# Kernel tuning notes

Hardware: AMD Instinct MI355X
Metric: run time of the kernel (lower is better)

## Reference

```python
"""Hybrid diffusion / flow-matching backbone: DEPTH layers of one shared trunk over a context prefix and latent tokens.
Inputs: x (BATCH, SEQ, D_MODEL) noisy latent tokens on a GRID_W-wide grid; c (BATCH, D_MODEL) conditioning vector;
ctx (BATCH, CTX_LEN, D_MODEL) context tokens; c_ctx (D_MODEL,) learned context modulation vector; per-layer weights stacked on a leading DEPTH axis.
Output: (BATCH, SEQ, D_MODEL) latent stream after the final RMSNorm.
Each layer: adaLN-modulated RMSNorm -> single combined input projection -> four parallel mixers
(FNet 2-D DFT groups, differential attention with 2-D axial rotary, Conformer conv module, multi-scale pooling)
-> per-branch projection to D_MODEL -> per-channel sigmoid-gated sum -> output projection -> gated residual;
then adaLN-modulated RMSNorm -> gated MLP with depthwise conv (ConvGLU) -> gated residual.
Context tokens use the same weights, modulated by c_ctx, and read only context tokens.
"""
import math
import jax
import jax.numpy as jnp
from jax import lax

D_MODEL = 1024
BATCH = 2
SEQ = 8192
DEPTH = 2

GRID_W = 64
CTX_LEN = 256
EPS = 1e-6
F32 = jnp.float32

F_GROUPS = 4
F_GROUP_DIM = D_MODEL // 16
F_WIDTH = F_GROUPS * F_GROUP_DIM
DA_HEADS = 4
DA_QK_DIM = D_MODEL // 16
DA_V_DIM = 2 * DA_QK_DIM
DA_QK_WIDTH = DA_HEADS * 2 * DA_QK_DIM
DA_WIDTH = DA_HEADS * DA_V_DIM
ATT_SCALE = DA_QK_DIM ** -0.5
QBLOCK = 128
ROPE_BASE = 10000.0
CV_WIDTH = D_MODEL // 4
CONV_TAPS = 31
POOL_WINDOWS = (2, 4, 8, 16)
P_GROUP_DIM = D_MODEL // 16
P_WIDTH = len(POOL_WINDOWS) * P_GROUP_DIM
N_BRANCH = 4
D_FF = ((8 * D_MODEL // 3 + 127) // 128) * 128
FFN_TAPS = 3

OFF_F = 0
OFF_Q = OFF_F + F_WIDTH
OFF_K = OFF_Q + DA_QK_WIDTH
OFF_V = OFF_K + DA_QK_WIDTH
OFF_C = OFF_V + DA_WIDTH
OFF_P = OFF_C + 2 * CV_WIDTH
OFF_G = OFF_P + P_WIDTH
IN_WIDTH = OFF_G + N_BRANCH * D_MODEL


def rmsnorm(x, g):
    xf = x.astype(F32)
    y = xf * lax.rsqrt(jnp.mean(xf * xf, axis=-1, keepdims=True) + EPS)
    return (y * g.astype(F32)).astype(x.dtype)


def layernorm(x, g, b):
    xf = x.astype(F32)
    mu = jnp.mean(xf, axis=-1, keepdims=True)
    var = jnp.mean(jnp.square(xf - mu), axis=-1, keepdims=True)
    return ((xf - mu) * lax.rsqrt(var + EPS) * g.astype(F32) + b.astype(F32)).astype(x.dtype)


def dwconv(x, w, b):
    taps = w.shape[0]
    pad = (taps - 1) // 2
    y = lax.conv_general_dilated(x, w[:, None, :].astype(x.dtype), (1,), [(pad, taps - 1 - pad)],
                                 dimension_numbers=('NWC', 'WIO', 'NWC'),
                                 feature_group_count=x.shape[-1])
    return y + b


def axial_tables(rows, dtype):
    nf = DA_QK_DIM // 4
    inv = ROPE_BASE ** (-jnp.arange(nf, dtype=F32) / nf)
    r = jnp.repeat(jnp.arange(rows, dtype=F32), GRID_W)
    col = jnp.tile(jnp.arange(GRID_W, dtype=F32), rows)
    ar = r[:, None] * inv
    ac = col[:, None] * inv
    sh = (rows * GRID_W, 1, 1, nf)
    return (jnp.cos(ar).reshape(sh).astype(dtype), jnp.sin(ar).reshape(sh).astype(dtype),
            jnp.cos(ac).reshape(sh).astype(dtype), jnp.sin(ac).reshape(sh).astype(dtype))


def rot_half(x, cos, sin):
    m = x.shape[-1] // 2
    x1, x2 = x[..., :m], x[..., m:]
    return jnp.concatenate([x1 * cos - x2 * sin, x2 * cos + x1 * sin], axis=-1)


def axial_rope(x, rope):
    cos_r, sin_r, cos_c, sin_c = rope
    n = x.shape[-1] // 2
    return jnp.concatenate([rot_half(x[..., :n], cos_r, sin_r), rot_half(x[..., n:], cos_c, sin_c)], axis=-1)


def diff_attention(q, k, v, lam):
    b, lq = q.shape[0], q.shape[1]
    nb = lq // QBLOCK
    qb = (q * ATT_SCALE).reshape(b, nb, QBLOCK, DA_HEADS, 2, DA_QK_DIM).swapaxes(0, 1)

    def block(qi):
        s = jnp.einsum('bqhmd,bkhmd->bhmqk', qi, k).astype(F32)
        pr = jax.nn.softmax(s, axis=-1)
        w = pr[:, :, 0] - lam * pr[:, :, 1]
        return jnp.einsum('bhqk,bkhd->bqhd', w.astype(v.dtype), v)

    o = lax.map(block, qb)
    return o.swapaxes(0, 1).reshape(b, lq, DA_HEADS, DA_V_DIM)


def fourier_mix(u):
    b, l, _ = u.shape
    ug = u.astype(F32).reshape(b, l, F_GROUPS, F_GROUP_DIM)
    y = jnp.real(jnp.fft.fft2(ug, axes=(1, 3), norm='ortho'))
    return y.reshape(b, l, F_WIDTH).astype(u.dtype)


def conformer_conv(u, dw_w, dw_b, ln_g, ln_b):
    a, gt = jnp.split(u, 2, axis=-1)
    z = a * jax.nn.sigmoid(gt)
    z = dwconv(z, dw_w, dw_b)
    z = layernorm(z, ln_g, ln_b)
    return jax.nn.silu(z)


def multiscale_pool(u, pool_w, pool_scale):
    b, l, _ = u.shape
    uf = u.astype(F32)
    csum = jnp.concatenate([jnp.zeros((b, 1, P_WIDTH), F32), jnp.cumsum(uf, axis=1)], axis=1)
    t = jnp.arange(l)
    means = []
    for g, win in enumerate(POOL_WINDOWS):
        lo = jnp.clip(t - win // 2, 0, l - 1)
        hi = jnp.clip(t + win - win // 2 - 1, 0, l - 1)
        cs = csum[..., g * P_GROUP_DIM:(g + 1) * P_GROUP_DIM]
        cnt = (hi - lo + 1).astype(F32)[None, :, None]
        means.append((cs[:, hi + 1] - cs[:, lo]) / cnt)
    d = (jnp.concatenate(means, axis=-1) - uf).astype(u.dtype)
    d = d.reshape(b, l, len(POOL_WINDOWS), P_GROUP_DIM)
    y = jnp.einsum('blgc,gcd->blgd', d, pool_w).reshape(b, l, P_WIDTH)
    return y * pool_scale


def token_mixer(p, k_ctx, v_ctx, rope, lam, lam_init, subln_g, conv_dw_w, conv_dw_b, conv_ln_g, conv_ln_b,
                pool_w, pool_scale, wo_f, wo_a, wo_c, wo_p, w_out):
    b, l, _ = p.shape
    u_f = p[..., OFF_F:OFF_Q]
    q = p[..., OFF_Q:OFF_K].reshape(b, l, DA_HEADS, 2, DA_QK_DIM)
    k = p[..., OFF_K:OFF_V].reshape(b, l, DA_HEADS, 2, DA_QK_DIM)
    v = p[..., OFF_V:OFF_C].reshape(b, l, DA_HEADS, DA_V_DIM)
    u_c = p[..., OFF_C:OFF_P]
    u_p = p[..., OFF_P:OFF_G]
    gates = jax.nn.sigmoid(p[..., OFF_G:].astype(F32)).astype(p.dtype).reshape(b, l, N_BRANCH, D_MODEL)
    if rope is None:
        keys, vals = k, v
    else:
        q = axial_rope(q, rope)
        keys = jnp.concatenate([k_ctx, axial_rope(k, rope)], axis=1)
        vals = jnp.concatenate([v_ctx, v], axis=1)
    o_a = diff_attention(q, keys, vals, lam)
    o_a = (rmsnorm(o_a, subln_g) * (1.0 - lam_init)).reshape(b, l, DA_WIDTH)
    y = (gates[:, :, 0] * (fourier_mix(u_f) @ wo_f)
         + gates[:, :, 1] * (o_a @ wo_a)
         + gates[:, :, 2] * (conformer_conv(u_c, conv_dw_w, conv_dw_b, conv_ln_g, conv_ln_b) @ wo_c)
         + gates[:, :, 3] * (multiscale_pool(u_p, pool_w, pool_scale) @ wo_p))
    return y @ w_out


def conv_ffn(h, w_up, dw_w, dw_b, w_down):
    val, gt = jnp.split(h @ w_up, 2, axis=-1)
    gt = jax.nn.gelu(dwconv(gt, dw_w, dw_b), approximate=False)
    return (val * gt) @ w_down


def setup_inputs(seed: int = 0) -> dict:
    key = jax.random.key(seed)
    ks = jax.random.split(key, 30)

    def nrm(i, shape, s):
        return jax.random.normal(ks[i], shape, F32) * s

    L, D = DEPTH, D_MODEL
    return {
        "x": nrm(0, (BATCH, SEQ, D), 1.0),
        "c": nrm(1, (BATCH, D), 1.0),
        "ctx": nrm(2, (BATCH, CTX_LEN, D), 1.0),
        "c_ctx": nrm(3, (D,), 1.0),
        "norm1_g": 1.0 + nrm(4, (L, D), 0.02),
        "norm2_g": 1.0 + nrm(5, (L, D), 0.02),
        "ada_w": nrm(6, (L, D, 6 * D), 0.5 * D ** -0.5),
        "ada_b": nrm(7, (L, 6 * D), 0.02),
        "w_in": nrm(8, (L, D, IN_WIDTH), D ** -0.5),
        "lam_q1": nrm(9, (L, DA_QK_DIM), 0.1),
        "lam_k1": nrm(10, (L, DA_QK_DIM), 0.1),
        "lam_q2": nrm(11, (L, DA_QK_DIM), 0.1),
        "lam_k2": nrm(12, (L, DA_QK_DIM), 0.1),
        "subln_g": 1.0 + nrm(13, (L, DA_V_DIM), 0.02),
        "conv_dw_w": nrm(14, (L, CONV_TAPS, CV_WIDTH), CONV_TAPS ** -0.5),
        "conv_dw_b": nrm(15, (L, CV_WIDTH), 0.02),
        "conv_ln_g": 1.0 + nrm(16, (L, CV_WIDTH), 0.02),
        "conv_ln_b": nrm(17, (L, CV_WIDTH), 0.02),
        "pool_w": nrm(18, (L, len(POOL_WINDOWS), P_GROUP_DIM, P_GROUP_DIM), P_GROUP_DIM ** -0.5),
        "pool_scale": 1.0 + nrm(19, (L, P_WIDTH), 0.02),
        "wo_f": nrm(20, (L, F_WIDTH, D), F_WIDTH ** -0.5),
        "wo_a": nrm(21, (L, DA_WIDTH, D), DA_WIDTH ** -0.5),
        "wo_c": nrm(22, (L, CV_WIDTH, D), CV_WIDTH ** -0.5),
        "wo_p": nrm(23, (L, P_WIDTH, D), P_WIDTH ** -0.5),
        "w_out": nrm(24, (L, D, D), D ** -0.5),
        "w_up": nrm(25, (L, D, 2 * D_FF), D ** -0.5),
        "ffn_dw_w": nrm(26, (L, FFN_TAPS, D_FF), FFN_TAPS ** -0.5),
        "ffn_dw_b": nrm(27, (L, D_FF), 0.02),
        "w_down": nrm(28, (L, D_FF, D), D_FF ** -0.5),
        "final_g": 1.0 + nrm(29, (D,), 0.02),
    }


def reference(x, c, ctx, c_ctx, norm1_g, norm2_g, ada_w, ada_b, w_in, lam_q1, lam_k1, lam_q2, lam_k2,
              subln_g, conv_dw_w, conv_dw_b, conv_ln_g, conv_ln_b, pool_w, pool_scale, wo_f, wo_a, wo_c,
              wo_p, w_out, w_up, ffn_dw_w, ffn_dw_b, w_down, final_g):
    b = x.shape[0]
    n_ctx = ctx.shape[1]
    rows = x.shape[1] // GRID_W
    rope = axial_tables(rows, x.dtype)
    for l in range(DEPTH):
        last = l == DEPTH - 1
        lam_init = 0.8 - 0.6 * math.exp(-0.3 * l)
        lam = (jnp.exp(jnp.sum(lam_q1[l].astype(F32) * lam_k1[l].astype(F32)))
               - jnp.exp(jnp.sum(lam_q2[l].astype(F32) * lam_k2[l].astype(F32))) + lam_init)
        mod_x = (jax.nn.silu(c) @ ada_w[l] + ada_b[l])[:, None, :]
        mod_c = (jax.nn.silu(c_ctx) @ ada_w[l] + ada_b[l])[None, None, :]
        sh1, sc1, g1, sh2, sc2, g2 = jnp.split(mod_x, 6, axis=-1)
        csh1, csc1, cg1, csh2, csc2, cg2 = jnp.split(mod_c, 6, axis=-1)

        hc = rmsnorm(ctx, norm1_g[l]) * (1.0 + csc1) + csh1
        if last:
            kv_c = hc @ w_in[l][:, OFF_K:OFF_C]
        else:
            pc = hc @ w_in[l]
            kv_c = pc[..., OFF_K:OFF_C]
        k_c = kv_c[..., :DA_QK_WIDTH].reshape(b, n_ctx, DA_HEADS, 2, DA_QK_DIM)
        v_c = kv_c[..., DA_QK_WIDTH:].reshape(b, n_ctx, DA_HEADS, DA_V_DIM)

        hx = rmsnorm(x, norm1_g[l]) * (1.0 + sc1) + sh1
        x = x + g1 * token_mixer(hx @ w_in[l], k_c, v_c, rope, lam, lam_init, subln_g[l], conv_dw_w[l],
                                 conv_dw_b[l], conv_ln_g[l], conv_ln_b[l], pool_w[l], pool_scale[l],
                                 wo_f[l], wo_a[l], wo_c[l], wo_p[l], w_out[l])
        hx2 = rmsnorm(x, norm2_g[l]) * (1.0 + sc2) + sh2
        x = x + g2 * conv_ffn(hx2, w_up[l], ffn_dw_w[l], ffn_dw_b[l], w_down[l])

        if not last:
            ctx = ctx + cg1 * token_mixer(pc, None, None, None, lam, lam_init, subln_g[l], conv_dw_w[l],
                                          conv_dw_b[l], conv_ln_g[l], conv_ln_b[l], pool_w[l], pool_scale[l],
                                          wo_f[l], wo_a[l], wo_c[l], wo_p[l], w_out[l])
            hc2 = rmsnorm(ctx, norm2_g[l]) * (1.0 + csc2) + csh2
            ctx = ctx + cg2 * conv_ffn(hc2, w_up[l], ffn_dw_w[l], ffn_dw_b[l], w_down[l])
    return rmsnorm(x, final_g)
```

## Files before the change

kernel.hip:

```cpp
#include <hip/hip_runtime.h>
#include <cstdio>
#include <cstdint>

#define LAS __attribute__((address_space(3)))
#define GAS __attribute__((address_space(1)))
typedef unsigned short bf16_t;
typedef short bf16x8 __attribute__((ext_vector_type(8)));
typedef short s16x4 __attribute__((ext_vector_type(4)));
typedef float f32x2 __attribute__((ext_vector_type(2)));
typedef float f32x4 __attribute__((ext_vector_type(4)));
typedef float f32x16 __attribute__((ext_vector_type(16)));
typedef unsigned u32x2 __attribute__((ext_vector_type(2)));
typedef unsigned u32x4 __attribute__((ext_vector_type(4)));

#ifndef MK_N_LAUNCHES
#define MK_N_LAUNCHES 1
#endif

constexpr int DM = 1024, SEQ = 8192, NBATCH = 2, CTXL = 256;
constexpr int ML = NBATCH * SEQ;
constexpr int MC = NBATCH * CTXL;
constexpr int MT = ML + MC;
constexpr int NIN = 6656, DFF = 2816, KCAT = 1280;
constexpr int KVL = CTXL + SEQ;
constexpr float EPS = 1e-6f;

constexpr size_t MiB = 1u << 20;
constexpr size_t WS_CTL = 0, CTL_ZERO_BYTES = 1 * MiB;
constexpr size_t WS_MOD = 1 * MiB;
constexpr size_t WS_ROPE = WS_MOD + 2 * 3 * 6144 * 4;
constexpr size_t WS_TW = WS_ROPE + 192 * 32 * 4;
constexpr size_t WS_XC = 2 * MiB;
constexpr size_t WS_WA = 4 * MiB;
constexpr size_t WS_WCAT = 17 * MiB;
constexpr size_t WS_WOUT = WS_WCAT + (size_t)1024 * 1280 * 2;
constexpr size_t WS_WUPG = WS_WOUT + (size_t)1024 * 1024 * 2;
constexpr size_t WS_WUPV = WS_WUPG + (size_t)2816 * 1024 * 2;
constexpr size_t WS_WDN = WS_WUPV + (size_t)2816 * 1024 * 2;
constexpr size_t WS_HX = 38 * MiB;
constexpr size_t WS_FA = WS_HX;
constexpr size_t WS_Q = 71 * MiB;
constexpr size_t WS_K = WS_Q + (size_t)MT * 512 * 2;
constexpr size_t WS_V = WS_K + (size_t)MT * 512 * 2;
constexpr size_t WS_Y = 71 * MiB;
constexpr size_t WS_G = 121 * MiB;
constexpr size_t WS_ACAT = 187 * MiB;
constexpr size_t WS_UF = 229 * MiB;
constexpr size_t WS_ZG = WS_UF + (size_t)MT * 256 * 2;
constexpr size_t WS_UP = WS_ZG + (size_t)MT * 256 * 2;
constexpr size_t WS_GT = 71 * MiB;
constexpr size_t WS_H = 162 * MiB;
constexpr size_t WS_END = 256 * MiB;
static_assert(WS_TW + 8192 * 8 <= WS_XC && WS_WDN + (size_t)1024 * 2816 * 2 <= WS_HX && WS_V + (size_t)MT * 512 * 2 <= WS_G && WS_G + (size_t)MT * 4096 <= WS_ACAT, "ws map 1");
static_assert(WS_ACAT + (size_t)MT * 1280 * 2 <= WS_UF && WS_UP + (size_t)MT * 256 * 2 <= WS_END && WS_GT + (size_t)MT * 2816 * 2 <= WS_H && WS_H + (size_t)MT * 2816 * 2 <= WS_END, "ws map 2");
static_assert(WS_HX + (size_t)MT * 1024 * 2 <= WS_Q && (size_t)2 * 4 * 128 * 64 * 64 * 8 <= (size_t)MT * 1024 * 2, "ws map 3");
constexpr int CW_TMO = 0, CW_CODE = 1, CW_BAR = 4096;

constexpr int RING_BYTES = 131072, LDSCTL_OFF = RING_BYTES, MISC_OFF = LDSCTL_OFF + 320, LDS_BYTES = 147456;

typedef __bf16 bf16x2_t __attribute__((ext_vector_type(2)));
__device__ __forceinline__ unsigned cvt2bf(float lo, float hi) { const f32x2 v = {lo, hi}; return __builtin_bit_cast(unsigned, __builtin_convertvector(v, bf16x2_t)); }
__device__ __forceinline__ float bf2f(unsigned v) { return __uint_as_float(v << 16); }
__device__ __forceinline__ float sigm(float x) { return 1.0f / (1.0f + __expf(-x)); }
__host__ __device__ __forceinline__ int in_map(int n) {
    if (n < 256) return n;
    if (n < 1280) { const int base = n < 768 ? 256 : 768, r = n - base, comp = r >> 6, p = r & 63, pp = p >> 1, e = p & 1;
        return base + comp * 64 + (pp < 16 ? 0 : 32) + (pp & 15) + 16 * e; }
    if (n < 1792) return n;
    if (n < 2304) { const int r = n - 1792; return 1792 + (r & 1) * 256 + (r >> 1); }
    return n;
}
namespace pg8 {
#define PG8_LAS __attribute__((address_space(3)))
typedef unsigned short bf16_t;
typedef short bf16x8 __attribute__((ext_vector_type(8)));
typedef float f32x4 __attribute__((ext_vector_type(4)));
typedef unsigned u32x4 __attribute__((ext_vector_type(4)));
constexpr int BM = 256, BK = 64, HALF = 128, HTB = HALF * BK * 2  , STAGE_BYTES = 8 * HTB, NXCD = 8, WGM = 8;

__host__ __device__ __forceinline__ int lds_byte(int r, int c) { const int st = (r >> 4) * 2 + (c >> 5), rr = r & 15, cc = c & 31, ob = rr * 64 + cc * 2; return st * 1024 + (ob ^ (((ob >> 9) & 1) << 5)); }
__host__ __device__ __forceinline__ void stage_rc(int b, int& R, int& C) { const int st = b / 1024, sb = b % 1024, swz = sb ^ (((sb >> 9) & 1) << 5); R = (st >> 1) * 16 + swz / 64; C = (st & 1) * 32 + (swz % 64) / 2; }
__host__ __device__ __forceinline__ int perm32(int rho) { const int n = rho >> 4, i = rho & 15; return 8 * (i >> 2) + 4 * n + (i & 3); }

struct Unit { int pm, pn; };
struct Gemm { const bf16_t* A; const bf16_t* Bt; int M, N, K; };

struct StaticOrder {
    int nM, nN, nwg, G, c;
    __host__ __device__ void init(int M, int N, int G_, int c_) { nM = M / BM; nN = N / BM; nwg = nM * nN; G = G_; c = c_; }
    __host__ __device__ bool next(int i, Unit& u) const {
        const long L = (long)i * G + c; if (L >= nwg) return false;
        int wgid = (int)L; { const int q = nwg / NXCD, r = nwg % NXCD, xcd = wgid % NXCD, off = wgid / NXCD; wgid = (xcd < r ? xcd * (q + 1) : r * (q + 1) + (xcd - r) * q) + off; }
        const int nig = WGM * nN, gid = wgid / nig, fm = gid * WGM, gsz = (nM - fm) < WGM ? (nM - fm) : WGM;
        u.pm = fm + ((wgid % nig) % gsz); u.pn = (wgid % nig) / gsz; return true;
    }
    __device__ __forceinline__ void a_ready(const Unit&) const {}
    __device__ __forceinline__ void done(const Unit&) const {}
};
__device__ __forceinline__ unsigned cvt_pk_bf16(float lo, float hi) { return cvt2bf(lo, hi); }
typedef float f32x2 __attribute__((ext_vector_type(2)));
__device__ __forceinline__ f32x2 gelu_pk(f32x2 v) {
    const f32x2 av = __builtin_elementwise_abs(v), d = av * 0.2316418882f + 1.0f;
    f32x2 t; t.x = __builtin_amdgcn_rcpf(d.x); t.y = __builtin_amdgcn_rcpf(d.y);
    f32x2 q = t * 0.5307027145f + (-0.7265760135f); q = q * t + 0.7107068705f; q = q * t + (-0.142248368f); q = q * t + 0.127414796f; q = q * t;
    const f32x2 s = (v * v) * (-0.72134752044f);
    f32x2 e; e.x = __builtin_amdgcn_exp2f(s.x); e.y = __builtin_amdgcn_exp2f(s.y);
    const f32x2 m = v * (q * e), r = v - m;
    f32x2 o; o.x = v.x < 0.f ? m.x : r.x; o.y = v.y < 0.f ? m.y : r.y; return o;
}

typedef unsigned u32x2 __attribute__((ext_vector_type(2)));
__device__ __forceinline__ u32x4 pack8(const f32x4 a, const f32x4 b) { u32x4 w; w.x = cvt_pk_bf16(a[0], a[1]); w.y = cvt_pk_bf16(a[2], a[3]); w.z = cvt_pk_bf16(b[0], b[1]); w.w = cvt_pk_bf16(b[2], b[3]); return w; }

struct EpiIn {
    static constexpr bool PERM = true, AFTER_DRAIN = false, RESCALE = false;
    bf16_t *UF, *ZG, *UP, *Q, *K, *V; unsigned char* G; const float* rope;
    __device__ __forceinline__ void operator()(const f32x4 (&acc)[2][2][4][2], const Unit& u, int wr, int wc, int fr, int fq) const {
        const int pm = u.pm, pn = u.pn; const bool lat = pm < 64; const int R0 = pm * 256;
        const int kv0 = lat ? ((pm >> 5) * 8448 + 256 + ((pm & 31) << 8)) : ((pm - 64) * 8448);
        const int rl = wr * 64 + fr, cl = wc * 32 + 8 * fq;
        if (pn == 0 || pn == 9) {
            bf16_t* dst = (pn == 0 ? UF : UP);
#pragma unroll
            for (int ai = 0; ai < 2; ++ai)
#pragma unroll
                for (int m = 0; m < 4; ++m) { const int rr = ai * 128 + m * 16 + rl;
#pragma unroll
                    for (int bj = 0; bj < 2; ++bj) *(u32x4*)(dst + (size_t)(R0 + rr) * 256 + bj * 128 + cl) = pack8(acc[ai][bj][m][0], acc[ai][bj][m][1]); }
        } else if (pn <= 4) {
            const bool isq = pn <= 2; bf16_t* dst = isq ? Q : K; const int rowbase = isq ? R0 : kv0, colbase = (isq ? pn - 1 : pn - 3) * 256; const float sc = isq ? 0.125f : 1.0f;
#pragma unroll
            for (int ai = 0; ai < 2; ++ai)
#pragma unroll
                for (int m = 0; m < 4; ++m) { const int rr = ai * 128 + m * 16 + rl;
                    f32x4 cs = {1.f, 1.f, 1.f, 1.f}, sn = {0.f, 0.f, 0.f, 0.f};
                    if (lat) { const int t = (R0 & 8191) + rr; const int pos = (wc & 1) ? 128 + (t & 63) : (t >> 6);
                        cs = *(const f32x4*)(rope + pos * 32 + 4 * fq); sn = *(const f32x4*)(rope + pos * 32 + 16 + 4 * fq); }
                    cs = cs * sc; sn = sn * sc;
#pragma unroll
                    for (int bj = 0; bj < 2; ++bj) { const f32x4 a = acc[ai][bj][m][0], b = acc[ai][bj][m][1]; f32x4 oa, ob;
                        oa[0] = a[0] * cs[0] - a[1] * sn[0]; oa[1] = a[1] * cs[0] + a[0] * sn[0]; oa[2] = a[2] * cs[1] - a[3] * sn[1]; oa[3] = a[3] * cs[1] + a[2] * sn[1];
                        ob[0] = b[0] * cs[2] - b[1] * sn[2]; ob[1] = b[1] * cs[2] + b[0] * sn[2]; ob[2] = b[2] * cs[3] - b[3] * sn[3]; ob[3] = b[3] * cs[3] + b[2] * sn[3];
                        *(u32x4*)(dst + (size_t)(rowbase + rr) * 512 + colbase + bj * 128 + cl) = pack8(oa, ob); } }
        } else if (pn <= 6) {
#pragma unroll
            for (int ai = 0; ai < 2; ++ai)
#pragma unroll
                for (int m = 0; m < 4; ++m) { const int rr = ai * 128 + m * 16 + rl;
#pragma unroll
                    for (int bj = 0; bj < 2; ++bj) *(u32x4*)(V + (size_t)(kv0 + rr) * 512 + (pn - 5) * 256 + bj * 128 + cl) = pack8(acc[ai][bj][m][0], acc[ai][bj][m][1]); }
        } else if (pn <= 8) {
#pragma unroll
            for (int ai = 0; ai < 2; ++ai)
#pragma unroll
                for (int m = 0; m < 4; ++m) { const int rr = ai * 128 + m * 16 + rl;
#pragma unroll
                    for (int bj = 0; bj < 2; ++bj) { const f32x4 a = acc[ai][bj][m][0], b = acc[ai][bj][m][1];
                        u32x2 w; w.x = cvt_pk_bf16(a[0] * sigm(a[1]), a[2] * sigm(a[3])); w.y = cvt_pk_bf16(b[0] * sigm(b[1]), b[2] * sigm(b[3]));
                        *(u32x2*)(ZG + (size_t)(R0 + rr) * 256 + (pn - 7) * 128 + bj * 64 + (cl >> 1)) = w; } }
        } else {
#pragma unroll
            for (int ai = 0; ai < 2; ++ai)
#pragma unroll
                for (int m = 0; m < 4; ++m) { const int rr = ai * 128 + m * 16 + rl;
#pragma unroll
                    for (int bj = 0; bj < 2; ++bj) { u32x2 w;
#pragma unroll
                        for (int n = 0; n < 2; ++n) { const f32x4 a = acc[ai][bj][m][n]; unsigned q = 0;
#pragma unroll
                            for (int j = 0; j < 4; ++j) { float s = sigm(a[j]) * 255.0f + 0.5f; s = s < 1.0f ? 1.0f : s; q |= ((unsigned)s) << (8 * j); }
                            if (n == 0) w.x = q; else w.y = q; }
                        *(u32x2*)(G + (size_t)(R0 + rr) * 4096 + (pn - 10) * 256 + bj * 128 + cl) = w; } }
        }
    }
};

struct EpiBf {
    static constexpr bool PERM = true, AFTER_DRAIN = false, RESCALE = false;
    bf16_t* O; int ldc;
    __device__ __forceinline__ void operator()(const f32x4 (&acc)[2][2][4][2], const Unit& u, int wr, int wc, int fr, int fq) const {
        const int row0 = u.pm * 256 + wr * 64 + fr, col0 = u.pn * 256 + wc * 32 + 8 * fq;
#pragma unroll
        for (int ai = 0; ai < 2; ++ai)
#pragma unroll
            for (int m = 0; m < 4; ++m)
#pragma unroll
                for (int bj = 0; bj < 2; ++bj) *(u32x4*)(O + (size_t)(row0 + ai * 128 + m * 16) * ldc + col0 + bj * 128) = pack8(acc[ai][bj][m][0], acc[ai][bj][m][1]);
    }
};

struct EpiRes {
    static constexpr bool PERM = false, AFTER_DRAIN = false, RESCALE = false;
    const float* base_lat; const float* base_ctx; float* out_lat; float* out_ctx; const float* mod; int goff;
    __device__ __forceinline__ void operator()(const f32x4 (&acc)[2][2][4][2], const Unit& u, int wr, int wc, int fr, int fq) const {
        const int pm = u.pm; const bool lat = pm < 64; const int mrow = lat ? (pm >> 5) : 2;
        const float* base = lat ? base_lat + (size_t)pm * 256 * 1024 : base_ctx + (size_t)(pm - 64) * 256 * 1024;
        float* out = lat ? out_lat + (size_t)pm * 256 * 1024 : out_ctx + (size_t)(pm - 64) * 256 * 1024;
        const int col0 = u.pn * 256 + wc * 32 + 4 * fq;
        f32x4 gv[2][2];
#pragma unroll
        for (int bj = 0; bj < 2; ++bj)
#pragma unroll
            for (int n = 0; n < 2; ++n) gv[bj][n] = *(const f32x4*)(mod + mrow * 6144 + goff + col0 + bj * 128 + n * 16);
#pragma unroll
        for (int ai = 0; ai < 2; ++ai)
#pragma unroll
            for (int m = 0; m < 4; ++m) { const size_t ro = (size_t)(ai * 128 + wr * 64 + m * 16 + fr) * 1024 + col0;
#pragma unroll
                for (int bj = 0; bj < 2; ++bj)
#pragma unroll
                    for (int n = 0; n < 2; ++n) { const size_t off = ro + bj * 128 + n * 16; const f32x4 b = *(const f32x4*)(base + off); *(f32x4*)(out + off) = b + gv[bj][n] * acc[ai][bj][m][n]; } }
    }
};

struct EpiVal {
    static constexpr bool PERM = true, AFTER_DRAIN = false, RESCALE = false;
    const bf16_t* GT; bf16_t* H; const float* dww; const float* dwb;
    __device__ __forceinline__ void operator()(const f32x4 (&acc)[2][2][4][2], const Unit& u, int wr, int wc, int fr, int fq) const {
        const int pm = u.pm; const bool lat = pm < 64; const int R0 = pm * 256, t0 = lat ? (R0 & 8191) : 0, L = lat ? 8192 : 256;
        const int rl = wr * 64 + fr;
#pragma unroll
        for (int bj = 0; bj < 2; ++bj) { const int col = u.pn * 256 + bj * 128 + wc * 32 + 8 * fq;
            f32x4 w0[2], w1[2], w2[2], bb[2];
#pragma unroll
            for (int n = 0; n < 2; ++n) { w0[n] = *(const f32x4*)(dww + col + 4 * n); w1[n] = *(const f32x4*)(dww + 2816 + col + 4 * n); w2[n] = *(const f32x4*)(dww + 5632 + col + 4 * n); bb[n] = *(const f32x4*)(dwb + col + 4 * n); }
#pragma unroll
            for (int ai = 0; ai < 2; ++ai)
#pragma unroll
                for (int m = 0; m < 4; ++m) { const int rr = ai * 128 + m * 16 + rl, t = t0 + rr; const bf16_t* gp = GT + (size_t)(R0 + rr) * 2816 + col;
                    u32x4 gm = {0u, 0u, 0u, 0u}, gq = {0u, 0u, 0u, 0u}; const u32x4 g0 = *(const u32x4*)gp;
                    if (t > 0) gm = *(const u32x4*)(gp - 2816);
                    if (t < L - 1) gq = *(const u32x4*)(gp + 2816);
                    f32x4 o[2];
#pragma unroll
                    for (int n = 0; n < 2; ++n) { f32x4 c;
#pragma unroll
                        for (int j = 0; j < 4; ++j) { const int e = 4 * n + j; const unsigned wm = gm[e >> 1], wz = g0[e >> 1], wp = gq[e >> 1];
                            const float xm = (e & 1) ? __uint_as_float(wm & 0xffff0000u) : __uint_as_float(wm << 16), xz = (e & 1) ? __uint_as_float(wz & 0xffff0000u) : __uint_as_float(wz << 16),
                                        xp = (e & 1) ? __uint_as_float(wp & 0xffff0000u) : __uint_as_float(wp << 16);
                            c[j] = w0[n][j] * xm + w1[n][j] * xz + w2[n][j] * xp + bb[n][j]; }
                        const f32x2 ga = gelu_pk((f32x2){c[0], c[1]}), gb = gelu_pk((f32x2){c[2], c[3]});
                        const f32x4 v = acc[ai][bj][m][n]; o[n] = (f32x4){v[0] * ga.x, v[1] * ga.y, v[2] * gb.x, v[3] * gb.y}; }
                    *(u32x4*)(H + (size_t)(R0 + rr) * 2816 + col) = pack8(o[0], o[1]); }
        }
    }
};

struct EpiBranch {
    static constexpr bool PERM = true, AFTER_DRAIN = false, RESCALE = true;
    const unsigned char* G; bf16_t* Y;
    __device__ __forceinline__ void rescale(f32x4 (&acc)[2][2][4][2], const Unit& u, int t, int wr, int wc, int fr, int fq) const {
        const int bp = (t == 4) ? 0 : (t == 12) ? 1 : 2;
        const __amdgpu_buffer_rsrc_t rs = __builtin_amdgcn_make_buffer_rsrc((void*)G, 0, MT * 4096, 0x00020000);
        const int voff = (u.pm * 256 + wr * 64 + fr) * 4096 + u.pn * 256 + wc * 32 + 8 * fq;
#pragma unroll
        for (int ai = 0; ai < 2; ++ai)
#pragma unroll
            for (int m = 0; m < 4; ++m) {
#pragma unroll
                for (int bj = 0; bj < 2; ++bj) { const int so = (ai * 128 + m * 16) * 4096 + bj * 128 + bp * 1024;
                    const u32x2 p = __builtin_bit_cast(u32x2, __builtin_amdgcn_raw_buffer_load_b64(rs, voff, so, 0)), q = __builtin_bit_cast(u32x2, __builtin_amdgcn_raw_buffer_load_b64(rs, voff, so + 1024, 0));
#pragma unroll
                    for (int n = 0; n < 2; ++n) { const unsigned pw = n ? p.y : p.x, qw = n ? q.y : q.x;
#pragma unroll
                        for (int j = 0; j < 4; ++j) acc[ai][bj][m][n][j] *= (float)((pw >> (8 * j)) & 255u) * __builtin_amdgcn_rcpf((float)((qw >> (8 * j)) & 255u)); } }
                asm volatile("" ::: "memory"); }
    }
    __device__ __forceinline__ void operator()(const f32x4 (&acc)[2][2][4][2], const Unit& u, int wr, int wc, int fr, int fq) const {
        const int row0 = u.pm * 256 + wr * 64 + fr, col0 = u.pn * 256 + wc * 32 + 8 * fq;
#pragma unroll
        for (int ai = 0; ai < 2; ++ai)
#pragma unroll
            for (int m = 0; m < 4; ++m)
#pragma unroll
                for (int bj = 0; bj < 2; ++bj) { const size_t r = (size_t)(row0 + ai * 128 + m * 16); const u32x2 p = *(const u32x2*)(G + r * 4096 + 3072 + col0 + bj * 128);
                    f32x4 o[2];
#pragma unroll
                    for (int n = 0; n < 2; ++n) { const unsigned pw = n ? p.y : p.x;
#pragma unroll
                        for (int j = 0; j < 4; ++j) o[n][j] = acc[ai][bj][m][n][j] * ((float)((pw >> (8 * j)) & 255u) * (1.0f / 255.0f)); }
                    *(u32x4*)(Y + r * 1024 + col0 + bj * 128) = pack8(o[0], o[1]); }
    }
};

template <class Epi, class Sched, bool ALIGN_EPI = false, bool SP2 = false>
__device__ __forceinline__ void gemm_phase(PG8_LAS unsigned char* lds, const Gemm g, const Sched& S, const Epi& E, const int tid) {
    const int wid = __builtin_amdgcn_readfirstlane(tid >> 6), lane = tid & 63, wr = wid >> 2, wc = wid & 3, fr = lane & 15, fq = lane >> 4;
    const int K = g.K, nt = K / BK;
    unsigned voffA[2], voffB[2];
#pragma unroll
    for (int i = 0; i < 2; ++i) { int R, C; stage_rc(tid * 16 + i * 8192, R, C); const int Rb = Epi::PERM ? ((R & ~31) + perm32(R & 31)) : R;
        voffA[i] = (unsigned)(R * K + C) * 2u; voffB[i] = (unsigned)(Rb * K + C) * 2u; }
    const size_t kstep = (size_t)(BK * 2);
    const size_t hstep = (size_t)HALF * K * 2;
    const size_t tstep = 2 * hstep;
    const unsigned ldsw = (unsigned)wid * 1024u;
    const int aoff = lds_byte(wr * 64 + fr, fq * 8), boff = lds_byte(wc * 32 + fr, fq * 8);
#define PG8_SA(b, h) (((b) * 2 + (h)) * HTB)
#define PG8_SB(b, h) ((4 + (b) * 2 + (h)) * HTB)
#define PG8_STAGE(bufoff, gbase, voff) do { _Pragma("unroll") for (int _i = 0; _i < 2; ++_i) \
        __builtin_amdgcn_global_load_lds((const unsigned*)((const char*)(gbase) + (voff)[_i]), (PG8_LAS unsigned*)(lds + (bufoff) + ldsw + _i * 8192), 16, 0, 0); } while (0)
#define PG8_LDA(dst, b, h) do { _Pragma("unroll") for (int m = 0; m < 4; ++m) _Pragma("unroll") for (int k = 0; k < 2; ++k) dst[m][k] = *(const PG8_LAS bf16x8*)(lds + PG8_SA(b, h) + aoff + m * 2048 + k * 1024); } while (0)
#define PG8_LDB(dst, b, h) do { _Pragma("unroll") for (int n = 0; n < 2; ++n) _Pragma("unroll") for (int k = 0; k < 2; ++k) dst[n][k] = *(const PG8_LAS bf16x8*)(lds + PG8_SB(b, h) + boff + n * 2048 + k * 1024); } while (0)
#define PG8_MMA(ai, bj, At, Bt) do { __builtin_amdgcn_s_setprio(1); _Pragma("unroll") for (int m = 0; m < 4; ++m) _Pragma("unroll") for (int n = 0; n < 2; ++n) _Pragma("unroll") for (int k = 0; k < 2; ++k) \
        acc[ai][bj][m][n] = __builtin_amdgcn_mfma_f32_16x16x32_bf16(Bt[n][k], At[m][k], acc[ai][bj][m][n], 0, 0, 0); __builtin_amdgcn_s_setprio(0); } while (0)
#define PG8_WAIT_V(n) asm volatile("s_waitcnt vmcnt(" #n ")" ::: "memory")
#define PG8_WAIT_L(n) asm volatile("s_waitcnt lgkmcnt(" #n ")" ::: "memory")
#define PG8_BAR __builtin_amdgcn_s_barrier()
#define PG8_SCHED __builtin_amdgcn_sched_barrier(0)
    Unit cur, nxt; int ui = 0;
    if (!S.next(0, cur)) return;
    f32x4 acc[2][2][4][2];
#pragma unroll
    for (int a = 0; a < 2; ++a)
#pragma unroll
        for (int b = 0; b < 2; ++b)
#pragma unroll
            for (int m = 0; m < 4; ++m)
#pragma unroll
                for (int n = 0; n < 2; ++n) acc[a][b][m][n] = (f32x4){0.f, 0.f, 0.f, 0.f};
    bf16x8 At[4][2], B0[2][2], B1[2][2];
    const char* cA = (const char*)g.A + (size_t)cur.pm * tstep; const char* cB = (const char*)g.Bt + (size_t)cur.pn * tstep;
    S.a_ready(cur);
    if constexpr (SP2) {
        PG8_STAGE(PG8_SB(0, 0), cB, voffB); PG8_STAGE(PG8_SB(0, 1), cB + hstep, voffB); PG8_STAGE(PG8_SA(0, 0), cA, voffA); PG8_STAGE(PG8_SA(0, 1), cA + hstep, voffA);
        if (wr == 1) PG8_BAR;
        PG8_WAIT_V(2); PG8_BAR;
        PG8_STAGE(PG8_SB(1, 0), cB + kstep, voffB); PG8_STAGE(PG8_SA(1, 0), cA + kstep, voffA); PG8_STAGE(PG8_SB(1, 1), cB + hstep + kstep, voffB);
        PG8_WAIT_V(6); PG8_BAR;
    } else {
        PG8_STAGE(PG8_SB(0, 0), cB, voffB); PG8_STAGE(PG8_SA(0, 0), cA, voffA); PG8_STAGE(PG8_SB(0, 1), cB + hstep, voffB); PG8_STAGE(PG8_SA(0, 1), cA + hstep, voffA);
        if (wr == 1) PG8_BAR;
        PG8_WAIT_V(4); PG8_BAR;
        PG8_STAGE(PG8_SB(1, 0), cB + kstep, voffB); PG8_STAGE(PG8_SA(1, 0), cA + kstep, voffA); PG8_STAGE(PG8_SB(1, 1), cB + hstep + kstep, voffB);
        PG8_WAIT_V(6); PG8_BAR;
    }
    for (;;) {
        const bool has_next = S.next(ui + 1, nxt);
        const char* nA = has_next ? (const char*)g.A + (size_t)nxt.pm * tstep : cA; const char* nB = has_next ? (const char*)g.Bt + (size_t)nxt.pn * tstep : cB;
        for (int t = 0; t < nt; t += 2) {
            if constexpr (Epi::RESCALE) { if (t == 4 || t == 12 || t == 16) E.rescale(acc, cur, t, wr, wc, fr, fq); }
            const bool last = (t == nt - 2);
            const char* a1 = cA + (size_t)(t + 1) * kstep;
            const char* a2 = last ? nA : cA + (size_t)(t + 2) * kstep; const char* b2 = last ? nB : cB + (size_t)(t + 2) * kstep;
            const char* a3 = a2 + kstep; const char* b3 = b2 + kstep;
            if (last && has_next) S.a_ready(nxt);
            if constexpr (SP2) {
            PG8_LDB(B0, 0, 0); PG8_LDB(B1, 0, 1); PG8_SCHED; PG8_LDA(At, 0, 0); PG8_STAGE(PG8_SA(1, 1), a1 + hstep, voffA);
            PG8_WAIT_V(8); PG8_WAIT_L(0); PG8_BAR; PG8_MMA(0, 0, At, B0); PG8_MMA(0, 1, At, B1); PG8_BAR; PG8_SCHED;
            PG8_LDA(At, 0, 1); PG8_STAGE(PG8_SB(0, 0), b2, voffB); PG8_STAGE(PG8_SB(0, 1), b2 + hstep, voffB); PG8_STAGE(PG8_SA(0, 0), a2, voffA);
            PG8_WAIT_V(8); PG8_WAIT_L(0); PG8_BAR; PG8_MMA(1, 0, At, B0); PG8_MMA(1, 1, At, B1); PG8_BAR; PG8_SCHED;
            PG8_LDB(B0, 1, 0); PG8_LDB(B1, 1, 1); PG8_SCHED; PG8_LDA(At, 1, 0); PG8_STAGE(PG8_SA(0, 1), a2 + hstep, voffA);
            PG8_WAIT_V(8); PG8_WAIT_L(0); PG8_BAR; PG8_MMA(0, 0, At, B0); PG8_MMA(0, 1, At, B1); PG8_BAR; PG8_SCHED;
            PG8_LDA(At, 1, 1); PG8_STAGE(PG8_SB(1, 0), b3, voffB); PG8_STAGE(PG8_SB(1, 1), b3 + hstep, voffB); PG8_STAGE(PG8_SA(1, 0), a3, voffA);
            PG8_WAIT_V(8); PG8_WAIT_L(0); PG8_BAR; PG8_MMA(1, 0, At, B0); PG8_MMA(1, 1, At, B1); PG8_BAR; PG8_SCHED;
            } else {
            PG8_LDB(B0, 0, 0); PG8_SCHED; PG8_LDA(At, 0, 0); PG8_STAGE(PG8_SA(1, 1), a1 + hstep, voffA);
            PG8_WAIT_L(8); PG8_BAR; PG8_WAIT_L(0); PG8_MMA(0, 0, At, B0); PG8_BAR; PG8_SCHED;
            PG8_LDB(B1, 0, 1); PG8_STAGE(PG8_SB(0, 0), b2, voffB);
            PG8_BAR; PG8_WAIT_L(0); PG8_MMA(0, 1, At, B1); PG8_BAR;
            PG8_LDA(At, 0, 1); PG8_STAGE(PG8_SA(0, 0), a2, voffA);
            PG8_BAR; PG8_WAIT_L(0); PG8_MMA(1, 0, At, B0); PG8_BAR; PG8_SCHED;
            PG8_STAGE(PG8_SB(0, 1), b2 + hstep, voffB);
            PG8_WAIT_V(6); PG8_BAR; PG8_MMA(1, 1, At, B1); PG8_BAR;
            PG8_LDB(B0, 1, 0); PG8_SCHED; PG8_LDA(At, 1, 0); PG8_STAGE(PG8_SA(0, 1), a2 + hstep, voffA);
            PG8_WAIT_L(8); PG8_BAR; PG8_WAIT_L(0); PG8_MMA(0, 0, At, B0); PG8_BAR; PG8_SCHED;
            PG8_LDB(B1, 1, 1); PG8_STAGE(PG8_SB(1, 0), b3, voffB);
            PG8_BAR; PG8_WAIT_L(0); PG8_MMA(0, 1, At, B1); PG8_BAR;
            PG8_LDA(At, 1, 1); PG8_STAGE(PG8_SA(1, 0), a3, voffA);
            PG8_BAR; PG8_WAIT_L(0); PG8_MMA(1, 0, At, B0); PG8_BAR; PG8_SCHED;
            PG8_STAGE(PG8_SB(1, 1), b3 + hstep, voffB);
            PG8_WAIT_V(6); PG8_BAR; PG8_MMA(1, 1, At, B1); PG8_BAR;
            }
        }
        if constexpr (ALIGN_EPI) { if (wr == 0) PG8_BAR; }
        if constexpr (!Epi::AFTER_DRAIN) { E(acc, cur, wr, wc, fr, fq); S.done(cur); }
        if (!has_next) break;
#pragma unroll
        for (int a = 0; a < 2; ++a)
#pragma unroll
            for (int b = 0; b < 2; ++b)
#pragma unroll
                for (int m = 0; m < 4; ++m)
#pragma unroll
                    for (int n = 0; n < 2; ++n) acc[a][b][m][n] = (f32x4){0.f, 0.f, 0.f, 0.f};
        cur = nxt; cA = nA; cB = nB; ++ui;
        if constexpr (ALIGN_EPI) { if (wr == 1) PG8_BAR; }
    }
    PG8_WAIT_V(0);
    if constexpr (!ALIGN_EPI) { if (wr == 0) PG8_BAR; }
    PG8_BAR;
    if constexpr (Epi::AFTER_DRAIN) { E.fused(acc, cur, wr, wc, fr, fq, lds, wid, lane); S.done(cur); }
#undef PG8_SA
#undef PG8_SB
#undef PG8_STAGE
#undef PG8_LDA
#undef PG8_LDB
#undef PG8_MMA
#undef PG8_WAIT_V
#undef PG8_WAIT_L
#undef PG8_BAR
#undef PG8_SCHED
}
}
namespace att {
constexpr int NW = 8, QBLK = 32, KVBLK = 64, LDQ = 512, LDO = KCAT;
constexpr int SHM_V = 16384, SHM_K = 16384, SHM_ATTN = 2 * SHM_V + 2 * SHM_K + NW * 64 * 4;
constexpr float THR = 8.f;
#ifndef ATT_SDEPTH
#define ATT_SDEPTH 1
#endif
constexpr int SDEPTH = ATT_SDEPTH;
#define KSWZ(row, colB) ((row) * 256 + ((colB) ^ (((row) & 7) << 4)))
#define SBAR() __builtin_amdgcn_sched_barrier(0)
__device__ __forceinline__ int crow(int r, int hi) { return (r & 3) + 8 * (r >> 2) + 4 * hi; }
__device__ __forceinline__ unsigned cvtpk(float lo, float hi) { return cvt2bf(lo, hi); }

__device__ __forceinline__ void partialSM(f32x16& p0, f32x16& p1, float& m_reg, float& mn, float& alpha) {
  constexpr float C = 1.4426950408889634f;
  float pmax = p0[0];
#pragma unroll
  for (int r = 1; r < 16; ++r) pmax = fmaxf(pmax, p0[r]);
#pragma unroll
  for (int r = 0; r < 16; ++r) pmax = fmaxf(pmax, p1[r]);
  { auto rr = __builtin_amdgcn_permlane32_swap(__float_as_uint(pmax), __float_as_uint(pmax), false, false);
    pmax = fmaxf(__uint_as_float(rr[0]), __uint_as_float(rr[1])); }
  if (__builtin_expect(__all(pmax - m_reg <= THR), 1)) { mn = m_reg; alpha = 1.f; }
  else { mn = fmaxf(m_reg, pmax); alpha = __builtin_amdgcn_exp2f((m_reg - mn) * C); m_reg = mn; }
  const float mnC = -mn * C;
#pragma unroll
  for (int r = 0; r < 16; ++r) p0[r] = fmaf(p0[r], C, mnC);
#pragma unroll
  for (int r = 0; r < 16; ++r) p1[r] = fmaf(p1[r], C, mnC);
#pragma unroll
  for (int r = 0; r < 16; ++r) p0[r] = __builtin_amdgcn_exp2f(p0[r]);
}
__device__ __forceinline__ void finishSM(f32x16& p0, f32x16& p1, float alpha, float& l_reg, bf16x8& pa0, bf16x8& pa1, bf16x8& pa2, bf16x8& pa3) {
#pragma unroll
  for (int r = 0; r < 16; ++r) p1[r] = __builtin_amdgcn_exp2f(p1[r]);
  float ps = 0;
#pragma unroll
  for (int r = 0; r < 16; ++r) ps += p0[r];
#pragma unroll
  for (int r = 0; r < 16; ++r) ps += p1[r];
  { auto rr = __builtin_amdgcn_permlane32_swap(__float_as_uint(ps), __float_as_uint(ps), false, false);
    ps = __uint_as_float(rr[0]) + __uint_as_float(rr[1]); }
  l_reg = l_reg * alpha + ps;
#define PK4(P, BASE, OUT) do { unsigned a0 = cvtpk(P[BASE + 0], P[BASE + 1]), a1 = cvtpk(P[BASE + 2], P[BASE + 3]);   \
    unsigned b0 = cvtpk(P[BASE + 4], P[BASE + 5]), b1 = cvtpk(P[BASE + 6], P[BASE + 7]);                              \
    auto r0 = __builtin_amdgcn_permlane32_swap(a0, b0, false, false); auto r1 = __builtin_amdgcn_permlane32_swap(a1, b1, false, false); \
    u32x4 w = {r0[0], r1[0], r0[1], r1[1]}; OUT = *reinterpret_cast<bf16x8*>(&w); } while (0)
  PK4(p0, 0, pa0); PK4(p0, 8, pa1); PK4(p1, 0, pa2); PK4(p1, 8, pa3);
#undef PK4
}
__device__ __forceinline__ void qkt(f32x16& p0, f32x16& p1, const char* Ks, const bf16x8* qr, int r32, int hi, int kcol) {
  p0 = f32x16{}; p1 = f32x16{};
#pragma unroll
  for (int d0 = 0; d0 < 4; ++d0) { const int cb = kcol + (d0 * 16 + hi * 8) * 2;
    const bf16x8 b0 = *reinterpret_cast<const bf16x8*>(Ks + KSWZ(r32, cb));
    const bf16x8 b1 = *reinterpret_cast<const bf16x8*>(Ks + KSWZ(32 + r32, cb));
    p0 = __builtin_amdgcn_mfma_f32_32x32x16_bf16(b0, qr[d0], p0, 0, 0, 0);
    p1 = __builtin_amdgcn_mfma_f32_32x32x16_bf16(b1, qr[d0], p1, 0, 0, 0); }
}
__device__ __forceinline__ int v_st(int k, int c) { const int kk = (k & ~0xC) | ((k & 4) << 1) | ((k & 8) >> 1); return ((kk >> 3) * 4 + (c >> 5)) * 512 + ((kk & 7) * 32 + (c & 31)) * 2; }
__device__ __forceinline__ int v_rd_base(int lane) { return ((lane & 3) << 3) | (((lane >> 2) & 3) << 6) | (((lane >> 4) & 1) << 5) | (((lane >> 5) & 1) << 8); }
constexpr int v_rd_off(int d0, int ks, int half) { return d0 * 512 + ks * 4096 + half * 2048; }
template <int OFF> __device__ __forceinline__ s16x4 tr_read(int vb) {
  s16x4 r; asm volatile("ds_read_b64_tr_b16 %0, %1 offset:%2" : "=&v"(r) : "v"(vb), "i"(OFF) : "memory"); return r;
}
template <int D0> __device__ __forceinline__ void pv_one(f32x16& od, int vb, bf16x8 pa0, bf16x8 pa1, bf16x8 pa2, bf16x8 pa3) {
  const s16x4 l0 = tr_read<v_rd_off(D0, 0, 0)>(vb), h0 = tr_read<v_rd_off(D0, 0, 1)>(vb), l1 = tr_read<v_rd_off(D0, 1, 0)>(vb), h1 = tr_read<v_rd_off(D0, 1, 1)>(vb);
  const s16x4 l2 = tr_read<v_rd_off(D0, 2, 0)>(vb), h2 = tr_read<v_rd_off(D0, 2, 1)>(vb), l3 = tr_read<v_rd_off(D0, 3, 0)>(vb), h3 = tr_read<v_rd_off(D0, 3, 1)>(vb);
  asm volatile("s_waitcnt lgkmcnt(0)" ::: "memory"); SBAR();
#define PK(L, H) (bf16x8){L[0], L[1], L[2], L[3], H[0], H[1], H[2], H[3]}
  od = __builtin_amdgcn_mfma_f32_32x32x16_bf16(pa0, PK(l0, h0), od, 0, 0, 0);
  od = __builtin_amdgcn_mfma_f32_32x32x16_bf16(pa1, PK(l1, h1), od, 0, 0, 0);
  od = __builtin_amdgcn_mfma_f32_32x32x16_bf16(pa2, PK(l2, h2), od, 0, 0, 0);
  od = __builtin_amdgcn_mfma_f32_32x32x16_bf16(pa3, PK(l3, h3), od, 0, 0, 0);
#undef PK
}
__device__ __forceinline__ void pv_d0(f32x16* o, int vb, bf16x8 pa0, bf16x8 pa1, bf16x8 pa2, bf16x8 pa3) {
  pv_one<0>(o[0], vb, pa0, pa1, pa2, pa3); pv_one<1>(o[1], vb, pa0, pa1, pa2, pa3); pv_one<2>(o[2], vb, pa0, pa1, pa2, pa3); pv_one<3>(o[3], vb, pa0, pa1, pa2, pa3);
}

__device__ __forceinline__ void attn_unit(const bf16_t* __restrict__ Qb, const bf16_t* __restrict__ Kh, const bf16_t* __restrict__ Vh, int nkeys,
                                          bf16_t* __restrict__ Ob, float lam, float osc, const float* __restrict__ sg, char* lds, const int tid) {
  const int wid = __builtin_amdgcn_readfirstlane(tid >> 6), lane = tid & 63, r32 = lane & 31, hi = lane >> 5;
  const int comp = wid >> 2, qw = wid & 3, kcol = comp * 128;
  char* V_lds = lds; char* K_lds = lds + 2 * SHM_V;
  float* ws = (float*)(lds + 2 * SHM_V + 2 * SHM_K) + wid * 64; float* li_l = ws; float* al_l = ws + 32;
  float m_reg = -1e30f, l_reg = 0; f32x16 o[4] = {}; bf16x8 qr[4];
  const bf16_t* Qw = Qb + (long)(qw * QBLK + r32) * LDQ + comp * 64 + hi * 8;
#pragma unroll
  for (int d0 = 0; d0 < 4; ++d0) qr[d0] = *reinterpret_cast<const bf16x8*>(Qw + d0 * 16);
  const int sr = tid >> 4, sc = (tid & 15) * 8, vst0 = v_st(sr, sc), vst1 = v_st(32 + sr, sc);
  const int vb0 = (int)(uintptr_t)V_lds + v_rd_base(lane);
  struct { bf16x8 vs0, vs1, ks0, ks1; } sr_[SDEPTH];
#define SLOAD(i, k0) do { sr_[i].vs0 = *reinterpret_cast<const bf16x8*>(&Vh[(long)((k0) + sr) * LDQ + sc]); sr_[i].vs1 = *reinterpret_cast<const bf16x8*>(&Vh[(long)((k0) + 32 + sr) * LDQ + sc]); \
    sr_[i].ks0 = *reinterpret_cast<const bf16x8*>(&Kh[(long)((k0) + sr) * LDQ + sc]); sr_[i].ks1 = *reinterpret_cast<const bf16x8*>(&Kh[(long)((k0) + 32 + sr) * LDQ + sc]); } while (0)
#define SWRITE(b, i) do { *(bf16x8*)(V_lds + (b) * SHM_V + vst0) = sr_[i].vs0;          \
    *(bf16x8*)(V_lds + (b) * SHM_V + vst1) = sr_[i].vs1; const int kc = sc * 2;               \
    *(bf16x8*)(K_lds + (b) * SHM_K + KSWZ(sr, kc)) = sr_[i].ks0;                       \
    *(bf16x8*)(K_lds + (b) * SHM_K + KSWZ(32 + sr, kc)) = sr_[i].ks1; } while (0)
#define SWAIT() do { if constexpr (SDEPTH == 2) asm volatile("s_waitcnt vmcnt(4)" ::: "memory"); else asm volatile("s_waitcnt vmcnt(0)" ::: "memory"); } while (0)
#define RESC(a) do { if (__any((a) < 1.f)) { if (hi == 0) al_l[r32] = (a); asm volatile("s_waitcnt lgkmcnt(0)" ::: "memory"); \
    _Pragma("unroll") for (int d = 0; d < 4; ++d) _Pragma("unroll") for (int r = 0; r < 16; ++r) o[d][r] *= al_l[crow(r, hi)]; } } while (0)
  f32x16 pA0, pA1, pB0, pB1; float mnA, mnB, alA, alB; bf16x8 pa0, pa1, pa2, pa3; const int NT = nkeys / KVBLK;
  constexpr int SE = 0, SO = SDEPTH - 1;
  SLOAD(SE, 0); asm volatile("s_waitcnt vmcnt(0)" ::: "memory"); SWRITE(0, SE); __syncthreads();
  qkt(pA0, pA1, K_lds, qr, r32, hi, kcol); partialSM(pA0, pA1, m_reg, mnA, alA);
  SLOAD(SO, KVBLK); if constexpr (SDEPTH == 2) { if (2 < NT) SLOAD(SE, 2 * KVBLK); }
  SWAIT(); SWRITE(1, SO); __syncthreads();
  for (int j = 1; j + 1 < NT; j += 2) {
    SBAR(); qkt(pB0, pB1, K_lds + SHM_K, qr, r32, hi, kcol);
    finishSM(pA0, pA1, alA, l_reg, pa0, pa1, pa2, pa3); SBAR();
    SLOAD(SO, (j + SDEPTH) * KVBLK); SBAR();
    pv_d0(o, vb0, pa0, pa1, pa2, pa3); partialSM(pB0, pB1, m_reg, mnB, alB);
    __syncthreads(); SWAIT(); SWRITE(0, SE);
    RESC(alB); __syncthreads();
    SBAR(); qkt(pA0, pA1, K_lds, qr, r32, hi, kcol);
    finishSM(pB0, pB1, alB, l_reg, pa0, pa1, pa2, pa3); SBAR();
    if (SDEPTH == 1 || j + 3 < NT) SLOAD(SE, (j + 1 + SDEPTH) * KVBLK); SBAR();
    pv_d0(o, vb0 + SHM_V, pa0, pa1, pa2, pa3); partialSM(pA0, pA1, m_reg, mnA, alA);
    __syncthreads(); SWAIT(); SWRITE(1, SO);
    RESC(alA); __syncthreads();
  }
  SBAR(); qkt(pB0, pB1, K_lds + SHM_K, qr, r32, hi, kcol);
  finishSM(pA0, pA1, alA, l_reg, pa0, pa1, pa2, pa3); SBAR();
  pv_d0(o, vb0, pa0, pa1, pa2, pa3); partialSM(pB0, pB1, m_reg, mnB, alB);
  __syncthreads(); RESC(alB);
  finishSM(pB0, pB1, alB, l_reg, pa0, pa1, pa2, pa3); SBAR();
  pv_d0(o, vb0 + SHM_V, pa0, pa1, pa2, pa3);
  if (hi == 0) li_l[r32] = l_reg; asm volatile("s_waitcnt lgkmcnt(0)" ::: "memory");
  float rli[16];
#pragma unroll
  for (int r = 0; r < 16; ++r) rli[r] = __builtin_amdgcn_rcpf(li_l[crow(r, hi)]);
  __syncthreads();
  float* XO = (float*)lds + qw * (32 * 128);
  if (comp == 1) {
#pragma unroll
    for (int r = 0; r < 16; ++r)
#pragma unroll
      for (int d0 = 0; d0 < 4; ++d0) XO[crow(r, hi) * 128 + d0 * 32 + r32] = o[d0][r] * rli[r];
  }
  __syncthreads();
  if (comp == 0) {
    float ss[16];
#pragma unroll
    for (int r = 0; r < 16; ++r) { float s = 0.f;
#pragma unroll
      for (int d0 = 0; d0 < 4; ++d0) { const float v = o[d0][r] * rli[r] - lam * XO[crow(r, hi) * 128 + d0 * 32 + r32]; o[d0][r] = v; s += v * v; }
      ss[r] = s; }
#pragma unroll
    for (int r = 0; r < 16; ++r) { float s = ss[r]; s += __shfl_xor(s, 1); s += __shfl_xor(s, 2); s += __shfl_xor(s, 4); s += __shfl_xor(s, 8); s += __shfl_xor(s, 16);
      ss[r] = osc / sqrtf(s * (1.0f / 128.0f) + EPS); }
    float gam[4];
#pragma unroll
    for (int d0 = 0; d0 < 4; ++d0) gam[d0] = sg[d0 * 32 + r32];
    asm volatile("s_waitcnt lgkmcnt(0)" ::: "memory");
    bf16_t* stg = (bf16_t*)XO;
#pragma unroll
    for (int r = 0; r < 16; ++r)
#pragma unroll
      for (int d0 = 0; d0 < 4; ++d0) stg[crow(r, hi) * 128 + d0 * 32 + r32] = (bf16_t)(cvtpk(o[d0][r] * ss[r] * gam[d0], 0.f) & 0xffffu);
    asm volatile("s_waitcnt lgkmcnt(0)" ::: "memory");
#pragma unroll
    for (int i = 0; i < 8; ++i) { const int row = i * 4 + (lane >> 4), ch = lane & 15; const u32x4 v = *(const u32x4*)(stg + row * 128 + ch * 8);
      *(u32x4*)(Ob + (long)(qw * QBLK + row) * LDO + ch * 8) = v; }
  }
  __syncthreads();
#undef SLOAD
#undef SWRITE
#undef SWAIT
#undef RESC
}
#undef KSWZ
#undef SBAR
}
typedef GAS unsigned gu32;
#define RLX_AGENT __ATOMIC_RELAXED, __HIP_MEMORY_SCOPE_AGENT
constexpr int PT_OFF = LDSCTL_OFF + 1024;
__device__ __forceinline__ unsigned long long ldptr(volatile LAS unsigned long long* PT, int i) {
    const unsigned long long v = PT[i];
    const unsigned lo = __builtin_amdgcn_readfirstlane((unsigned)v), hi = __builtin_amdgcn_readfirstlane((unsigned)(v >> 32));
    return ((unsigned long long)hi << 32) | lo;
}
#define XB_TMO      128
#define XB_XCNT(j)  (256  + 64 * (j))
#define XB_XSUB(j)  (1280 + 64 * (j))
#define XB_XGEN(j)  (2304 + 64 * (j))
#define XB_TOP      3328
#define XB_TOPGEN   3392
#define XCD_BAR_WORDS 3456
#define XB_SPIN_CAP (1u << 18)

__device__ __forceinline__ unsigned xb_ld(unsigned* p)              { return __hip_atomic_load(p, __ATOMIC_RELAXED, __HIP_MEMORY_SCOPE_AGENT); }
__device__ __forceinline__ unsigned xb_add(unsigned* p, unsigned v) { return __hip_atomic_fetch_add(p, v, __ATOMIC_RELAXED, __HIP_MEMORY_SCOPE_AGENT); }
__device__ __forceinline__ unsigned xb_xcc_id() { return (unsigned)__builtin_amdgcn_s_getreg((3 << 11) | 20) & 0xFu; }
#define XB_SPIN(cond, bar) do { unsigned _sp = 0; while (cond) { __builtin_amdgcn_s_sleep(1); \
    if ((++_sp & 255u) == 0u) { if (xb_ld(&(bar)[XB_TMO])) break; if (_sp > XB_SPIN_CAP) { atomicAdd(&(bar)[XB_TMO], 1u); break; } } } } while (0)

struct XcdBarrier {
    unsigned* bar; unsigned x;
    volatile LAS unsigned* st;
};

__device__ __forceinline__ XcdBarrier xcd_barrier_post(unsigned* bar, volatile LAS unsigned* st) {
    XcdBarrier b; b.bar = bar; b.x = xb_xcc_id(); b.st = st;
    if (threadIdx.x == 0) (void)xb_add(&bar[XB_XCNT(b.x)], 1u);
    return b;
}
__device__ __forceinline__ void xcd_barrier_complete(unsigned* bar, unsigned x, unsigned& nloc, unsigned& nx) {
    const unsigned G = gridDim.x * gridDim.y * gridDim.z;
    unsigned sum, cnt, mine, sp = 0u;
    for (;;) {
        sum = 0u; cnt = 0u; mine = 0u;
#pragma unroll
        for (unsigned j = 0; j < 16; ++j) { const unsigned c = xb_ld(&bar[XB_XCNT(j)]); sum += c; cnt += (c > 0u) ? 1u : 0u; mine = (j == x) ? c : mine; }
        if (sum == G) break;
        __builtin_amdgcn_s_sleep(1);
        if ((++sp & 255u) == 0u) { if (xb_ld(&bar[XB_TMO])) break; if (sp > XB_SPIN_CAP) { atomicAdd(&bar[XB_TMO], 1u); break; } }
    }
    nloc = mine > 0u ? mine : 1u; nx = cnt > 0u ? cnt : 1u;
}

__device__ __forceinline__ void xcd_barrier(const XcdBarrier& b) {
    asm volatile("s_waitcnt vmcnt(0)" ::: "memory");
    __syncthreads();
    if (threadIdx.x == 0) {
        unsigned* bar = b.bar;
        __builtin_amdgcn_s_waitcnt(0);
        unsigned nloc = b.st[0], nx = b.st[1];
        if (nloc == 0u) { xcd_barrier_complete(bar, b.x, nloc, nx); b.st[0] = nloc; b.st[1] = nx; }
        const unsigned old = xb_add(&bar[XB_XSUB(b.x)], 1u);
        const unsigned gen = old / nloc;
        if (old + 1u == (gen + 1u) * nloc) {
            __builtin_amdgcn_fence(__ATOMIC_RELEASE, "agent");
            asm volatile("s_waitcnt vmcnt(0)" ::: "memory");
            const unsigned og = xb_add(&bar[XB_TOP], 1u);
            const unsigned tg = og / nx;
            if (og + 1u == (tg + 1u) * nx) xb_add(&bar[XB_TOPGEN], 1u);
            else XB_SPIN(xb_ld(&bar[XB_TOPGEN]) == tg, bar);
            __builtin_amdgcn_fence(__ATOMIC_ACQUIRE, "agent");
            xb_add(&bar[XB_XGEN(b.x)], 1u);
            asm volatile("s_waitcnt vmcnt(0)" ::: "memory");
        } else {
            XB_SPIN(xb_ld(&bar[XB_XGEN(b.x)]) == gen, bar);
            __builtin_amdgcn_fence(__ATOMIC_ACQUIRE, "agent");
            asm volatile("s_waitcnt vmcnt(0)" ::: "memory");
        }
    }
    __syncthreads();
}
__device__ __forceinline__ float wave_sum(float v) {
#pragma unroll
    for (int o = 1; o < 64; o <<= 1) v += __shfl_xor(v, o);
    return v;
}
__device__ __forceinline__ unsigned pk2(float lo, float hi) { return cvt2bf(lo, hi); }

template <int MAP  >
__device__ __forceinline__ void transpose_item(const float* W, int Nsrc, int coff, bf16_t* WT, int ldw, int koff, int nblk, LAS float* scr, int item, int lane) {
    const int kb = item / nblk, nb = item % nblk, k0 = 64 * kb, n0 = 32 * nb;
    const int nd = n0 + (lane & 31); const int scol = MAP ? in_map(nd) : nd + coff;
#pragma unroll 8
    for (int i = 0; i < 32; ++i) { const int kk = 2 * i + (lane >> 5); scr[kk * 33 + (lane & 31)] = W[(size_t)(k0 + kk) * Nsrc + scol]; }
    asm volatile("s_waitcnt lgkmcnt(0)" ::: "memory");
    const int c = lane & 7;
#pragma unroll
    for (int j = 0; j < 4; ++j) { const int n = (lane >> 3) + 8 * j; const LAS float* s = scr + (8 * c) * 33 + n;
        u32x4 o; o.x = pk2(s[0 * 33], s[1 * 33]); o.y = pk2(s[2 * 33], s[3 * 33]); o.z = pk2(s[4 * 33], s[5 * 33]); o.w = pk2(s[6 * 33], s[7 * 33]);
        *(u32x4*)(WT + (size_t)(n0 + n) * ldw + koff + k0 + 8 * c) = o; }
    asm volatile("s_waitcnt lgkmcnt(0)" ::: "memory");
}
struct WSrc { const float *w_in, *wo_f, *wo_a, *wo_c, *wo_p, *w_out, *w_up, *w_down; };
constexpr int IT_A = 16 * 208;
constexpr int IT_B0 = 4 * 32, IT_B1 = 8 * 32, IT_B2 = 4 * 32, IT_B3 = 4 * 32, IT_B4 = 16 * 32, IT_B5 = 16 * 88, IT_B6 = 16 * 88, IT_B7 = 44 * 32;
constexpr int IT_B = IT_B0 + IT_B1 + IT_B2 + IT_B3 + IT_B4 + IT_B5 + IT_B6 + IT_B7;
__device__ __forceinline__ void convert_A(const WSrc& S, unsigned char* ws, LAS float* scr, int gw, int NGW, int lane) {
    for (int it = gw; it < IT_A; it += NGW) transpose_item<1>(S.w_in, NIN, 0, (bf16_t*)(ws + WS_WA), 1024, 0, 208, scr, it, lane);
}
__device__ __forceinline__ void convert_B(const WSrc& S, unsigned char* ws, LAS float* scr, int gw, int NGW, int lane) {
    for (int it = gw; it < IT_B; it += NGW) { int r = it;
        if (r < IT_B0) { transpose_item<0>(S.wo_f, 1024, 0, (bf16_t*)(ws + WS_WCAT), KCAT, 0, 32, scr, r, lane); continue; } r -= IT_B0;
        if (r < IT_B1) { transpose_item<0>(S.wo_a, 1024, 0, (bf16_t*)(ws + WS_WCAT), KCAT, 256, 32, scr, r, lane); continue; } r -= IT_B1;
        if (r < IT_B2) { transpose_item<0>(S.wo_c, 1024, 0, (bf16_t*)(ws + WS_WCAT), KCAT, 768, 32, scr, r, lane); continue; } r -= IT_B2;
        if (r < IT_B3) { transpose_item<0>(S.wo_p, 1024, 0, (bf16_t*)(ws + WS_WCAT), KCAT, 1024, 32, scr, r, lane); continue; } r -= IT_B3;
        if (r < IT_B4) { transpose_item<0>(S.w_out, 1024, 0, (bf16_t*)(ws + WS_WOUT), 1024, 0, 32, scr, r, lane); continue; } r -= IT_B4;
        if (r < IT_B5) { transpose_item<0>(S.w_up, 2 * DFF, DFF, (bf16_t*)(ws + WS_WUPG), 1024, 0, 88, scr, r, lane); continue; } r -= IT_B5;
        if (r < IT_B6) { transpose_item<0>(S.w_up, 2 * DFF, 0, (bf16_t*)(ws + WS_WUPV), 1024, 0, 88, scr, r, lane); continue; } r -= IT_B6;
        transpose_item<0>(S.w_down, 1024, 0, (bf16_t*)(ws + WS_WDN), DFF, 0, 32, scr, r, lane);
    }
}

__device__ __forceinline__ void mod_phase(const float* c, const float* c_ctx, const float* ada_w, const float* ada_b, float* MOD, LAS unsigned char* lds, int vcu, int G, int tid, int wave, int lane) {
    LAS float* sil = (LAS float*)lds;
    LAS float* red = (LAS float*)(lds + 12288);
    for (int i = tid; i < 3072; i += 512) { const float v = i < 2048 ? c[i] : c_ctx[i - 2048]; sil[i] = v * sigm(v); }
    __syncthreads();
    for (int item = vcu; item < 192; item += G) {
        const int l = item / 96, n = (item % 96) * 64 + lane;
        const float* W = ada_w + (size_t)l * 1024 * 6144 + n;
        float a0 = 0.f, a1 = 0.f, a2 = 0.f;
        for (int k = wave * 128; k < wave * 128 + 128; k += 8) { float w[8];
#pragma unroll
            for (int i = 0; i < 8; ++i) w[i] = W[(size_t)(k + i) * 6144];
#pragma unroll
            for (int i = 0; i < 8; ++i) { a0 += sil[k + i] * w[i]; a1 += sil[1024 + k + i] * w[i]; a2 += sil[2048 + k + i] * w[i]; } }
        red[(wave * 3 + 0) * 64 + lane] = a0; red[(wave * 3 + 1) * 64 + lane] = a1; red[(wave * 3 + 2) * 64 + lane] = a2;
        __syncthreads();
        if (wave < 3) { float s = ada_b[l * 6144 + n];
#pragma unroll
            for (int w = 0; w < 8; ++w) s += red[(w * 3 + wave) * 64 + lane];
            MOD[(size_t)(l * 3 + wave) * 6144 + n] = s; }
        __syncthreads();
    }
}
__device__ __forceinline__ void tables_phase(float* ROPE, f32x2* TW, int gt, int NGT) {
    for (int i = gt; i < 192 * 16; i += NGT) { const int pos = i >> 4, f = i & 15; const float inv = powf(10000.0f, -(float)f / 16.0f); const float ang = (float)(pos < 128 ? pos : pos - 128) * inv;
        float s, c; sincosf(ang, &s, &c); ROPE[pos * 32 + f] = c; ROPE[pos * 32 + 16 + f] = s; }
    for (int i = gt; i < 8192; i += NGT) { float s, c; sincospif((float)i * (1.0f / 4096.0f), &s, &c); TW[i] = (f32x2){c, -s}; }
}

__device__ __forceinline__ void norm_phase(const float* src_lat, const float* src_ctx, int nrows, const float* gamma, const float* mod, int shoff, int scoff, bf16_t* HX, int gw, int NGW, int lane) {
    for (int m = gw; m < nrows; m += NGW) {
        const float* xr = m < ML ? src_lat + (size_t)m * DM : src_ctx + (size_t)(m - ML) * DM;
        const float* md = mod + (m < SEQ ? 0 : m < ML ? 1 : 2) * 6144;
        f32x4 v[4]; float s = 0.f;
#pragma unroll
        for (int j = 0; j < 4; ++j) { v[j] = ((const f32x4*)xr)[lane + 64 * j]; s += (v[j].x * v[j].x + v[j].y * v[j].y) + (v[j].z * v[j].z + v[j].w * v[j].w); }
        const float rstd = 1.0f / sqrtf(wave_sum(s) * (1.0f / DM) + EPS);
#pragma unroll
        for (int j = 0; j < 4; ++j) { const int col = 4 * lane + 256 * j;
            const f32x4 g = *(const f32x4*)(gamma + col), sc = *(const f32x4*)(md + scoff + col), sh = *(const f32x4*)(md + shoff + col);
            const f32x4 o = v[j] * rstd * g * (sc + 1.0f) + sh;
            u32x2 w; w.x = pk2(o.x, o.y); w.y = pk2(o.z, o.w); *(u32x2*)(HX + (size_t)m * DM + col) = w; }
    }
}
__device__ __forceinline__ void final_norm_phase(float* x, const float* gamma, int gw, int NGW, int lane) {
    for (int m = gw; m < ML; m += NGW) { f32x4* xr = (f32x4*)(x + (size_t)m * DM);
        f32x4 v[4]; float s = 0.f;
#pragma unroll
        for (int j = 0; j < 4; ++j) { v[j] = xr[lane + 64 * j]; s += (v[j].x * v[j].x + v[j].y * v[j].y) + (v[j].z * v[j].z + v[j].w * v[j].w); }
        const float rstd = 1.0f / sqrtf(wave_sum(s) * (1.0f / DM) + EPS);
#pragma unroll
        for (int j = 0; j < 4; ++j) { const f32x4 g = *(const f32x4*)(gamma + 4 * lane + 256 * j); xr[lane + 64 * j] = v[j] * rstd * g; }
    }
}

#define SWZ(row, colB) ((row) * 256 + ((colB) ^ (((row) & 7) << 4)))
__device__ __forceinline__ int crow_(int r, int hi) { return (r & 3) + 8 * (r >> 2) + 4 * hi; }
__device__ __forceinline__ bf16x8 pack_bf8(const float* v) { u32x4 w; w.x = pk2(v[0], v[1]); w.y = pk2(v[2], v[3]); w.z = pk2(v[4], v[5]); w.w = pk2(v[6], v[7]); return __builtin_bit_cast(bf16x8, w); }
__device__ __forceinline__ void fft1_phase(const bf16_t* UF, const f32x2* TW, unsigned* FA, LAS unsigned char* lds, int vcu, int G, int tid, int wave, int lane) {
    const int tr = wave >> 1, tc = wave & 1, r32 = lane & 31, hi = lane >> 5;
    bf16x8 aRe[8], aIm[8];
#pragma unroll
    for (int ks = 0; ks < 8; ++ks) { float cv[8], sv[8];
#pragma unroll
        for (int j = 0; j < 8; ++j) { const int idx = ((32 * tr + r32) * (16 * ks + 8 * hi + j)) & 127; float s, c; sincospif((float)idx * (1.0f / 64.0f), &s, &c); cv[j] = c; sv[j] = -s; }
        aRe[ks] = pack_bf8(cv); aIm[ks] = pack_bf8(sv); }
    for (int item = vcu; item < 512; item += G) {
        const int b = item >> 8, g = (item >> 6) & 3, l2 = item & 63;
#pragma unroll
        for (int i = 0; i < 2; ++i) { const int q = tid + 512 * i, l1 = q >> 3, c8 = (q & 7) * 8;
            const u32x4 v = *(const u32x4*)(UF + (size_t)(b * SEQ + 64 * l1 + l2) * 256 + g * 64 + c8);
#pragma unroll
            for (int e = 0; e < 8; ++e) { const unsigned w = v[e >> 1]; *(LAS bf16_t*)(lds + SWZ(c8 + e, l1 * 2)) = (bf16_t)((e & 1) ? (w >> 16) : (w & 0xffffu)); } }
        __syncthreads();
        f32x16 re = {}, im = {};
#pragma unroll
        for (int ks = 0; ks < 8; ++ks) { const bf16x8 bx = *(const LAS bf16x8*)(lds + SWZ(32 * tc + r32, (16 * ks + 8 * hi) * 2));
            re = __builtin_amdgcn_mfma_f32_32x32x16_bf16(aRe[ks], bx, re, 0, 0, 0); im = __builtin_amdgcn_mfma_f32_32x32x16_bf16(aIm[ks], bx, im, 0, 0, 0); }
        unsigned* dst = FA + ((size_t)((b * 4 + g) * 64 + l2) * 128) * 64 + 32 * tc + r32;
#pragma unroll
        for (int r = 0; r < 16; ++r) { const int k1 = 32 * tr + crow_(r, hi); const f32x2 t = TW[k1 * l2];
            dst[(size_t)k1 * 64] = pk2(re[r] * t.x - im[r] * t.y, re[r] * t.y + im[r] * t.x); }
        __syncthreads();
    }
}
__device__ __forceinline__ void fft2_phase(const unsigned* FA, bf16_t* ACAT, LAS unsigned char* lds, int vcu, int G, int tid, int wave, int lane) {
    const int tr = wave >> 1, tc = wave & 1, r32 = lane & 31, hi = lane >> 5;
    bf16x8 a2[8], b3[8];
#pragma unroll
    for (int ks = 0; ks < 8; ++ks) { float av[8], bv[8];
#pragma unroll
        for (int j = 0; j < 8; ++j) { const int R = 32 * tr + r32, k = 16 * ks + 8 * hi + j, k2 = R & 63, ll = k & 63; float s, c; sincospif((float)((k2 * ll) & 63) * (1.0f / 32.0f), &s, &c);
            av[j] = (R < 64) ? ((k < 64) ? c : s) : ((k < 64) ? -s : c);
            const int m = 32 * tc + r32; float s2, c2; sincospif((float)((m * ll) & 63) * (1.0f / 32.0f), &s2, &c2); bv[j] = (k < 64) ? c2 : s2; }
        a2[ks] = pack_bf8(av); b3[ks] = pack_bf8(bv); }
    LAS unsigned char* Bt = lds;
    LAS unsigned char* Zt = lds + 16384;
    for (int item = vcu; item < 1024; item += G) {
        const int b = item >> 9, g = (item >> 7) & 3, k1 = item & 127;
#pragma unroll
        for (int i = 0; i < 2; ++i) { const int q = tid + 512 * i, l2 = q >> 4, c4 = (q & 15) * 4;
            const u32x4 v = *(const u32x4*)(FA + ((size_t)((b * 4 + g) * 64 + l2) * 128 + k1) * 64 + c4);
#pragma unroll
            for (int e = 0; e < 4; ++e) { *(LAS bf16_t*)(Bt + SWZ(c4 + e, l2 * 2)) = (bf16_t)(v[e] & 0xffffu); *(LAS bf16_t*)(Bt + SWZ(c4 + e, (64 + l2) * 2)) = (bf16_t)(v[e] >> 16); } }
        __syncthreads();
        f32x16 z = {};
#pragma unroll
        for (int ks = 0; ks < 8; ++ks) { const bf16x8 bx = *(const LAS bf16x8*)(Bt + SWZ(32 * tc + r32, (16 * ks + 8 * hi) * 2)); z = __builtin_amdgcn_mfma_f32_32x32x16_bf16(a2[ks], bx, z, 0, 0, 0); }
#pragma unroll
        for (int r = 0; r < 16; ++r) { const int R = 32 * tr + crow_(r, hi); *(LAS bf16_t*)(Zt + SWZ(R & 63, ((R >> 6) * 64 + 32 * tc + r32) * 2)) = (bf16_t)(pk2(z[r], 0.f) & 0xffffu); }
        __syncthreads();
        if (wave < 4) { f32x16 y = {};
#pragma unroll
            for (int ks = 0; ks < 8; ++ks) { const bf16x8 ax = *(const LAS bf16x8*)(Zt + SWZ(32 * tr + r32, (16 * ks + 8 * hi) * 2)); y = __builtin_amdgcn_mfma_f32_32x32x16_bf16(ax, b3[ks], y, 0, 0, 0); }
#pragma unroll
            for (int r = 0; r < 16; ++r) { const int k2 = 32 * tr + crow_(r, hi); ACAT[(size_t)(b * SEQ + k1 + 128 * k2) * KCAT + g * 64 + 32 * tc + r32] = (bf16_t)(pk2(y[r] * 0.001381067932f, 0.f) & 0xffffu); } }
        __syncthreads();
    }
}
__device__ __forceinline__ void ctxdft_item(int item, const bf16_t* UF, bf16_t* ACAT, LAS unsigned char* lds, int tid, int wave, int lane) {
    const int b = item >> 4, g = (item >> 2) & 3, kc = item & 3;
    LAS float* xs = (LAS float*)lds; LAS f32x2* Zs = (LAS f32x2*)(lds + 65536); LAS f32x2* w256 = (LAS f32x2*)(lds + 98304); LAS f32x2* w64 = (LAS f32x2*)(lds + 98304 + 2048);
    for (int i = tid; i < 256 * 64; i += 512) { const int l = i >> 6, c = i & 63; xs[i] = bf2f(UF[(size_t)(ML + b * CTXL + l) * 256 + g * 64 + c]); }
    if (tid < 256) { float s, c; sincospif((float)tid * (1.0f / 128.0f), &s, &c); w256[tid] = (f32x2){c, s}; }
    if (tid < 64) { float s, c; sincospif((float)tid * (1.0f / 32.0f), &s, &c); w64[tid] = (f32x2){c, s}; }
    __syncthreads();
    float zr[8], zi[8];
#pragma unroll
    for (int j = 0; j < 8; ++j) { zr[j] = 0.f; zi[j] = 0.f; }
    const int kb = 64 * kc + wave * 8;
    for (int l = 0; l < 256; ++l) { const float x = xs[l * 64 + lane];
#pragma unroll
        for (int j = 0; j < 8; ++j) { const f32x2 cs = w256[((kb + j) * l) & 255]; zr[j] += x * cs.x; zi[j] -= x * cs.y; } }
#pragma unroll
    for (int j = 0; j < 8; ++j) Zs[(wave * 8 + j) * 64 + lane] = (f32x2){zr[j], zi[j]};
    __syncthreads();
    float y[8];
#pragma unroll
    for (int j = 0; j < 8; ++j) y[j] = 0.f;
    for (int c = 0; c < 64; ++c) { const f32x2 cs = w64[(lane * c) & 63];
#pragma unroll
        for (int j = 0; j < 8; ++j) { const f32x2 z = Zs[(wave * 8 + j) * 64 + c]; y[j] += z.x * cs.x + z.y * cs.y; } }
#pragma unroll
    for (int j = 0; j < 8; ++j) ACAT[(size_t)(ML + b * CTXL + kb + j) * KCAT + g * 64 + lane] = (bf16_t)(pk2(y[j] * (1.0f / 128.0f), 0.f) & 0xffffu);
    __syncthreads();
}

__device__ __forceinline__ void conv_item(int item, const bf16_t* ZG, const float* cw  , const float* cb, const float* lng, const float* lnb, bf16_t* ACAT, LAS unsigned char* lds, int tid, int wave, int lane) {
    const int row0 = item * 64; const bool lat = row0 < ML; const int s0 = lat ? (row0 & ~(SEQ - 1)) : (ML + ((row0 - ML) & ~(CTXL - 1))), s1 = s0 + (lat ? SEQ : CTXL);
    LAS float* zt = (LAS float*)lds;
#pragma unroll
    for (int i = 0; i < 6; ++i) { const int q = tid + 512 * i; if (q < 94 * 32) { const int rr = q >> 5, c8 = (q & 31) * 8, gr = row0 - 15 + rr;
        u32x4 v = {0u, 0u, 0u, 0u}; if (gr >= s0 && gr < s1) v = *(const u32x4*)(ZG + (size_t)gr * 256 + c8);
        *(LAS f32x4*)(zt + rr * 256 + c8) = (f32x4){bf2f(v.x & 0xffffu), __uint_as_float(v.x & 0xffff0000u), bf2f(v.y & 0xffffu), __uint_as_float(v.y & 0xffff0000u)};
        *(LAS f32x4*)(zt + rr * 256 + c8 + 4) = (f32x4){bf2f(v.z & 0xffffu), __uint_as_float(v.z & 0xffff0000u), bf2f(v.w & 0xffffu), __uint_as_float(v.w & 0xffff0000u)}; } }
    const int c = tid & 255, half = tid >> 8;
    float w[31];
#pragma unroll
    for (int t = 0; t < 31; ++t) w[t] = cw[t * 256 + c];
    float acc[32]; const float bias = cb[c];
#pragma unroll
    for (int r = 0; r < 32; ++r) acc[r] = bias;
    __syncthreads();
#pragma unroll
    for (int rr = 0; rr < 62; ++rr) { const float v = zt[(half * 32 + rr) * 256 + c];
#pragma unroll
        for (int r = 0; r < 32; ++r) { if (rr - r >= 0 && rr - r < 31) acc[r] += w[rr - r] * v; } }
    __syncthreads();
#pragma unroll
    for (int r = 0; r < 32; ++r) zt[(half * 32 + r) * 256 + c] = acc[r];
    __syncthreads();
    const f32x4 gg = *(const f32x4*)(lng + 4 * lane), bb = *(const f32x4*)(lnb + 4 * lane);
#pragma unroll
    for (int i = 0; i < 8; ++i) { const int r = wave * 8 + i; const f32x4 v = *(const LAS f32x4*)(zt + r * 256 + 4 * lane);
        const float mu = wave_sum((v.x + v.y) + (v.z + v.w)) * (1.0f / 256.0f); const f32x4 d = v - mu;
        const float var = wave_sum((d.x * d.x + d.y * d.y) + (d.z * d.z + d.w * d.w)) * (1.0f / 256.0f); const float rs = 1.0f / sqrtf(var + EPS);
        f32x4 o = d * rs * gg + bb; o.x *= sigm(o.x); o.y *= sigm(o.y); o.z *= sigm(o.z); o.w *= sigm(o.w);
        u32x2 pw; pw.x = pk2(o.x, o.y); pw.y = pk2(o.z, o.w); *(u32x2*)(ACAT + (size_t)(row0 + r) * KCAT + 768 + 4 * lane) = pw; }
    __syncthreads();
}
__device__ __forceinline__ void pool_phase(const bf16_t* UP, const float* pw  , const float* psc, bf16_t* ACAT, int nitems, int first, LAS unsigned char* lds, int G, int tid, int wave, int lane) {
    const int g = wave >> 1, tc = wave & 1, r32 = lane & 31, hi = lane >> 5;
    bf16x8 bw[4];
#pragma unroll
    for (int ks = 0; ks < 4; ++ks) { float v[8];
#pragma unroll
        for (int j = 0; j < 8; ++j) v[j] = pw[g * 4096 + (16 * ks + 8 * hi + j) * 64 + 32 * tc + r32];
        bw[ks] = pack_bf8(v); }
    const float osc = psc[g * 64 + 32 * tc + r32];
    LAS float* ut = (LAS float*)lds;
    LAS unsigned char* dt = lds + 81920;
    for (int item = first; item < nitems; item += G) {
        const int row0 = item * 64; const bool lat = row0 < ML; const int s0 = lat ? (row0 & ~(SEQ - 1)) : (ML + ((row0 - ML) & ~(CTXL - 1))), L = lat ? SEQ : CTXL, s1 = s0 + L;
#pragma unroll
        for (int i = 0; i < 5; ++i) { const int q = tid + 512 * i, rr = q >> 5, c8 = (q & 31) * 8, gr = row0 - 8 + rr;
            u32x4 v = {0u, 0u, 0u, 0u}; if (gr >= s0 && gr < s1) v = *(const u32x4*)(UP + (size_t)gr * 256 + c8);
            *(LAS f32x4*)(ut + rr * 256 + c8) = (f32x4){bf2f(v.x & 0xffffu), __uint_as_float(v.x & 0xffff0000u), bf2f(v.y & 0xffffu), __uint_as_float(v.y & 0xffff0000u)};
            *(LAS f32x4*)(ut + rr * 256 + c8 + 4) = (f32x4){bf2f(v.z & 0xffffu), __uint_as_float(v.z & 0xffff0000u), bf2f(v.w & 0xffffu), __uint_as_float(v.w & 0xffff0000u)}; }
        __syncthreads();
#pragma unroll
        for (int i = 0; i < 4; ++i) { const int q = tid + 512 * i, lr = q >> 5, c8 = (q & 31) * 8, gg = c8 >> 6, hw = 1 << gg, tt = row0 + lr - s0;
            f32x4 sa = {0.f, 0.f, 0.f, 0.f}, sb = {0.f, 0.f, 0.f, 0.f};
            for (int o = -hw; o < hw; ++o) { sa += *(const LAS f32x4*)(ut + (lr + 8 + o) * 256 + c8); sb += *(const LAS f32x4*)(ut + (lr + 8 + o) * 256 + c8 + 4); }
            const int lo = tt - hw < 0 ? 0 : tt - hw, hh = tt + hw - 1 > L - 1 ? L - 1 : tt + hw - 1; const float inv = 1.0f / (float)(hh - lo + 1);
            const f32x4 ua = *(const LAS f32x4*)(ut + (lr + 8) * 256 + c8), ub = *(const LAS f32x4*)(ut + (lr + 8) * 256 + c8 + 4);
            const f32x4 da = sa * inv - ua, db = sb * inv - ub;
            u32x4 w; w.x = pk2(da.x, da.y); w.y = pk2(da.z, da.w); w.z = pk2(db.x, db.y); w.w = pk2(db.z, db.w);
            *(LAS u32x4*)(dt + lr * 512 + ((((c8 >> 3) ^ (lr & 7)) << 4))) = w; }
        __syncthreads();
#pragma unroll
        for (int rt = 0; rt < 2; ++rt) { f32x16 y = {};
#pragma unroll
            for (int ks = 0; ks < 4; ++ks) { const int row = 32 * rt + r32, ch = (g * 64 + 16 * ks + 8 * hi) >> 3;
                const bf16x8 ax = *(const LAS bf16x8*)(dt + row * 512 + ((ch ^ (row & 7)) << 4)); y = __builtin_amdgcn_mfma_f32_32x32x16_bf16(ax, bw[ks], y, 0, 0, 0); }
#pragma unroll
            for (int r = 0; r < 16; ++r) ACAT[(size_t)(row0 + 32 * rt + crow_(r, hi)) * KCAT + 1024 + g * 64 + 32 * tc + r32] = (bf16_t)(pk2(y[r] * osc, 0.f) & 0xffffu); }
        __syncthreads();
    }
}
constexpr int NPHASE = 22;
struct Args { const float* in[30]; float* out; unsigned char* ws; int ph_lo, ph_hi, li, pad; };
__global__ void __launch_bounds__(512, 2) fwd_kernel(Args args) {
    extern __shared__ __attribute__((aligned(16))) unsigned char lds[];
    LAS unsigned char* L = (LAS unsigned char*)lds;
    volatile LAS unsigned* MISC = (volatile LAS unsigned*)(L + MISC_OFF);
    const int tid0 = threadIdx.x;
    const int G = gridDim.x, bx0 = blockIdx.x, vcu0 = (G % 8 == 0) ? (bx0 % 8) * (G / 8) + bx0 / 8 : bx0;
    const int NGW = G * 8;
    gu32* ctl = (gu32*)(args.ws + WS_CTL);
    for (int u = tid0; u < (LDS_BYTES - LDSCTL_OFF) / 4; u += 512) ((LAS unsigned*)(L + LDSCTL_OFF))[u] = 0u;
    __syncthreads();
    volatile LAS unsigned long long* PT = (volatile LAS unsigned long long*)(L + PT_OFF);
    if (tid0 == 0) {
#define PTW(i) PT[i] = (unsigned long long)args.in[i];
        PTW(0) PTW(1) PTW(2) PTW(3) PTW(4) PTW(5) PTW(6) PTW(7) PTW(8) PTW(9) PTW(10) PTW(11) PTW(12) PTW(13) PTW(14) PTW(15) PTW(16) PTW(17) PTW(18) PTW(19)
        PTW(20) PTW(21) PTW(22) PTW(23) PTW(24) PTW(25) PTW(26) PTW(27) PTW(28) PTW(29)
#undef PTW
        PT[30] = (unsigned long long)args.out; PT[31] = (unsigned long long)args.ws;
    }
    __syncthreads();
#define FRESH() int tid = tid0, vcu = vcu0, bx = bx0; asm volatile("" : "+v"(tid), "+s"(vcu), "+s"(bx)); const int lane = tid & 63, wave = __builtin_amdgcn_readfirstlane(tid >> 6), gw = vcu * 8 + wave; (void)lane; (void)gw; (void)bx; \
    LAS float* scr = (LAS float*)(L + wave * 16384); (void)scr;
#define PTR(i) ((const float*)(const GAS float*)ldptr(PT, (i)))
#define OUTP ((float*)(GAS float*)ldptr(PT, 30))
#define WSP ((unsigned char*)(GAS unsigned char*)ldptr(PT, 31))
    XcdBarrier bar; bar.bar = (unsigned*)(ctl + CW_BAR) + args.li * XCD_BAR_WORDS; bar.x = 0; bar.st = nullptr;
    if (MK_N_LAUNCHES != NPHASE) bar = xcd_barrier_post((unsigned*)(ctl + CW_BAR) + args.li * XCD_BAR_WORDS, MISC + 8);
#define GRID_BAR() do { if (MK_N_LAUNCHES == NPHASE) { if (tid0 == 0) __hip_atomic_store(ctl + CW_TMO, 0xBADBA0u, RLX_AGENT); } else { xcd_barrier(bar); } } while (0)
    const int lo = args.ph_lo, hi = args.ph_hi;
#ifndef PHASE_MASK
#define PHASE_MASK 0xFFF
#endif
#ifndef ATTM
#define ATTM 3
#endif
#ifndef X1REP
#define X1REP 0
#endif
#ifndef X1M
#define X1M 31
#endif
#define PH_EN(kind) ((PHASE_MASK >> (kind)) & 1)
#ifndef REP_MASK
#define REP_MASK 0
#endif
#define NREP(kind) (((REP_MASK >> (kind)) & 1) ? 2 : 1)
#define IN(k) (lo <= (k) && (k) < hi)
#define BOTH(k) (IN(k) && IN((k) + 1))
#define WSRC(S, l) WSrc S; S.w_in = PTR(8) + (size_t)(l) * 1024 * NIN; S.wo_f = PTR(20) + (size_t)(l) * 256 * 1024; S.wo_a = PTR(21) + (size_t)(l) * 512 * 1024; \
    S.wo_c = PTR(22) + (size_t)(l) * 256 * 1024; S.wo_p = PTR(23) + (size_t)(l) * 256 * 1024; S.w_out = PTR(24) + (size_t)(l) * 1024 * 1024; \
    S.w_up = PTR(25) + (size_t)(l) * 1024 * 2 * DFF; S.w_down = PTR(28) + (size_t)(l) * DFF * 1024;
#define ws WSP
#define MOD ((float*)(WSP + WS_MOD))
#define ROPE ((float*)(WSP + WS_ROPE))
#define TW ((f32x2*)(WSP + WS_TW))
#define XC ((float*)(WSP + WS_XC))
#define HX ((bf16_t*)(WSP + WS_HX))
#define FA ((f32x2*)(WSP + WS_FA))
#define Qb ((bf16_t*)(WSP + WS_Q))
#define Kb ((bf16_t*)(WSP + WS_K))
#define Vb ((bf16_t*)(WSP + WS_V))
#define Yb ((bf16_t*)(WSP + WS_Y))
#define Gb (WSP + WS_G)
#define ACAT ((bf16_t*)(WSP + WS_ACAT))
#define UF ((bf16_t*)(WSP + WS_UF))
#define ZG ((bf16_t*)(WSP + WS_ZG))
#define UP ((bf16_t*)(WSP + WS_UP))
#define GT ((bf16_t*)(WSP + WS_GT))
#define Hb ((bf16_t*)(WSP + WS_H))

    for (int rep = 0; rep < NREP(0); ++rep) if (PH_EN(0) && IN(0)) { FRESH();
        mod_phase(PTR(1), PTR(3), PTR(6), PTR(7), MOD, L, vcu, G, tid, wave, lane);
        tables_phase(ROPE, TW, vcu * 512 + tid, G * 512);
        WSRC(S0, 0); convert_A(S0, ws, scr, gw, NGW, lane); convert_B(S0, ws, scr, gw, NGW, lane);
        if (BOTH(0)) GRID_BAR();
    }
#pragma nounroll
    for (int l = 0; l < 2; ++l) {
        const int pb = 1 + 10 * l;
#define mod (MOD + l * 3 * 6144)
#define xl ((l == 0) ? PTR(0) : (const float*)OUTP)
#define xc ((l == 0) ? PTR(2) : (const float*)XC)
        const int Mact = (l == 0) ? MT : ML;
        for (int rep = 0; rep < NREP(1); ++rep) if (PH_EN(1) && IN(pb)) { FRESH(); norm_phase(xl, xc, MT, PTR(4) + l * DM, mod, 0, 1024, HX, gw, NGW, lane); if (BOTH(pb)) GRID_BAR(); }
        for (int rep = 0; rep < NREP(2); ++rep) if (PH_EN(2) && IN(pb + 1)) { FRESH();
            pg8::Gemm g{HX, (const bf16_t*)(ws + WS_WA), MT, NIN, 1024}; pg8::StaticOrder S; S.init(MT, NIN, G, bx);
            pg8::EpiIn E{UF, ZG, UP, Qb, Kb, Vb, Gb, ROPE};
            pg8::gemm_phase<pg8::EpiIn, pg8::StaticOrder, true, true>(L, g, S, E, tid);
            if (BOTH(pb + 1)) GRID_BAR();
        }
        for (int rep = 0; rep < NREP(3); ++rep) if (PH_EN(3) && IN(pb + 2)) { FRESH();
            for (int r1 = 0; r1 < ((X1REP & 1) ? 2 : 1); ++r1) if (X1M & 1) fft1_phase(UF, TW, (unsigned*)FA, L, vcu, G, tid, wave, lane);
            for (int r1 = 0; r1 < ((X1REP & 2) ? 2 : 1); ++r1) if (X1M & 2) for (int it = vcu; it < Mact / 64; it += G) conv_item(it, ZG, PTR(14) + l * 31 * 256, PTR(15) + l * 256, PTR(16) + l * 256, PTR(17) + l * 256, ACAT, L, tid, wave, lane);
            for (int r1 = 0; r1 < ((X1REP & 4) ? 2 : 1); ++r1) if (X1M & 4) pool_phase(UP, PTR(18) + l * 4 * 4096, PTR(19) + l * 256, ACAT, Mact / 64, (vcu + 248) % G, L, G, tid, wave, lane);
            if ((X1M & 8) && l == 0) for (int it = (vcu + 224) % G; it < 32; it += G) ctxdft_item(it, UF, ACAT, L, tid, wave, lane);
            WSRC(S1, 1);
            for (int r1 = 0; r1 < ((X1REP & 16) ? 2 : 1); ++r1) if (!(X1M & 16)) {} else if (l == 0) convert_A(S1, ws, scr, gw, NGW, lane); else convert_B(S1, ws, scr, gw, NGW, lane);
            if (BOTH(pb + 2)) GRID_BAR();
        }
        for (int rep = 0; rep < NREP(4); ++rep) if (PH_EN(4) && IN(pb + 3)) { FRESH();
            if (ATTM & 1) fft2_phase((const unsigned*)FA, ACAT, L, vcu, G, tid, wave, lane);
            const float lam_init = (l == 0) ? 0.2f : 0.35550906759096926f;
            const float d1 = wave_sum(PTR(9)[l * 64 + lane] * PTR(10)[l * 64 + lane]), d2 = wave_sum(PTR(11)[l * 64 + lane] * PTR(12)[l * 64 + lane]);
            const float lam = __builtin_bit_cast(float, __builtin_amdgcn_readfirstlane(__builtin_bit_cast(int, expf(d1) - expf(d2) + lam_init)));
            const int nun = 512 + (l == 0 ? 16 : 0);
            if (ATTM & 2) for (int u = vcu; u < nun; u += G) {
                int b, h, row0, nkeys;
                if (u < 512) { const int x = (u & 255) >> 5, qb = (u & 31) + 32 * (u >> 8); b = x >> 2; h = x & 3; row0 = b * SEQ + qb * 128; nkeys = KVL; }
                else { const int v = u - 512; b = v >> 3; h = (v >> 1) & 3; row0 = ML + b * CTXL + (v & 1) * 128; nkeys = CTXL; }
                att::attn_unit(Qb + (size_t)row0 * 512 + h * 128, Kb + (size_t)b * KVL * 512 + h * 128, Vb + (size_t)b * KVL * 512 + h * 128, nkeys,
                               ACAT + (size_t)row0 * KCAT + 256 + h * 128, lam, 1.0f - lam_init, PTR(13) + l * 128, (char*)lds, tid);
            }
            if (BOTH(pb + 3)) GRID_BAR();
        }
        for (int rep = 0; rep < NREP(5); ++rep) if (PH_EN(5) && IN(pb + 4)) { FRESH();
            pg8::Gemm g{ACAT, (const bf16_t*)(ws + WS_WCAT), Mact, 1024, KCAT}; pg8::StaticOrder S; S.init(Mact, 1024, G, bx);
            pg8::EpiBranch E{Gb, Yb};
            pg8::gemm_phase<pg8::EpiBranch, pg8::StaticOrder, true, true>(L, g, S, E, tid);
            if (BOTH(pb + 4)) GRID_BAR();
        }
        for (int rep = 0; rep < (l == 0 ? NREP(6) : 1); ++rep) if (PH_EN(6) && IN(pb + 5)) { FRESH();
            pg8::Gemm g{Yb, (const bf16_t*)(ws + WS_WOUT), Mact, 1024, 1024}; pg8::StaticOrder S; S.init(Mact, 1024, G, bx);
            pg8::EpiRes E{xl, xc, OUTP, XC, mod, 2048};
            pg8::gemm_phase<pg8::EpiRes, pg8::StaticOrder, true, true>(L, g, S, E, tid);
            if (BOTH(pb + 5)) GRID_BAR();
        }
        for (int rep = 0; rep < NREP(7); ++rep) if (PH_EN(7) && IN(pb + 6)) { FRESH(); norm_phase(OUTP, XC, Mact, PTR(5) + l * DM, mod, 3072, 4096, HX, gw, NGW, lane); if (BOTH(pb + 6)) GRID_BAR(); }
        for (int rep = 0; rep < NREP(8); ++rep) if (PH_EN(8) && IN(pb + 7)) { FRESH();
            pg8::Gemm g{HX, (const bf16_t*)(ws + WS_WUPG), Mact, DFF, 1024}; pg8::StaticOrder S; S.init(Mact, DFF, G, bx);
            pg8::EpiBf E{GT, DFF};
            pg8::gemm_phase<pg8::EpiBf, pg8::StaticOrder, true, true>(L, g, S, E, tid);
            if (BOTH(pb + 7)) GRID_BAR();
        }
        for (int rep = 0; rep < NREP(9); ++rep) if (PH_EN(9) && IN(pb + 8)) { FRESH();
            pg8::Gemm g{HX, (const bf16_t*)(ws + WS_WUPV), Mact, DFF, 1024}; pg8::StaticOrder S; S.init(Mact, DFF, G, bx);
            pg8::EpiVal E{GT, Hb, PTR(26) + l * 3 * DFF, PTR(27) + l * DFF};
            pg8::gemm_phase<pg8::EpiVal, pg8::StaticOrder, true, true>(L, g, S, E, tid);
            if (BOTH(pb + 8)) GRID_BAR();
        }
        if (PH_EN(10) && IN(pb + 9)) { FRESH();
            pg8::Gemm g{Hb, (const bf16_t*)(ws + WS_WDN), Mact, 1024, DFF}; pg8::StaticOrder S; S.init(Mact, 1024, G, bx);
            pg8::EpiRes E{OUTP, XC, OUTP, XC, mod, 5120};
            pg8::gemm_phase<pg8::EpiRes, pg8::StaticOrder, true, true>(L, g, S, E, tid);
            if (BOTH(pb + 9)) GRID_BAR();
        }
    }
    if (PH_EN(11) && IN(21)) { FRESH(); final_norm_phase(OUTP, PTR(29), gw, NGW, lane); }
#undef IN
#undef BOTH
#undef mod
#undef xl
#undef xc
#undef ws
#undef MOD
#undef ROPE
#undef TW
#undef XC
#undef HX
#undef FA
#undef Qb
#undef Kb
#undef Vb
#undef Yb
#undef Gb
#undef ACAT
#undef UF
#undef ZG
#undef UP
#undef GT
#undef Hb
#undef PTR
#undef OUTP
#undef WSP
}

extern "C" void kernel_launch(void* const* d_in, const int* in_sizes, int n_in, void* d_out, int out_size, void* d_ws, size_t ws_size, hipStream_t stream) {
    static int grid = 0;
    if (grid == 0) {
        if (n_in != 30 || in_sizes[0] != ML * DM || out_size != ML * DM || ws_size < WS_END) {
            fprintf(stderr, "kernel_launch: unexpected shapes: n_in %d in0 %d out %d ws %zu (need >= %zu)\n", n_in, n_in > 0 ? in_sizes[0] : -1, out_size, ws_size, (size_t)WS_END); grid = -1; return; }
        int dev = 0, cus = 0, per_cu = 0;
        if (hipGetDevice(&dev) != hipSuccess || hipDeviceGetAttribute(&cus, hipDeviceAttributeMultiprocessorCount, dev) != hipSuccess) { grid = -1; return; }
        if (hipFuncSetAttribute((const void*)fwd_kernel, hipFuncAttributeMaxDynamicSharedMemorySize, LDS_BYTES) != hipSuccess) { fprintf(stderr, "kernel_launch: hipFuncSetAttribute failed\n"); grid = -1; return; }
        if (hipOccupancyMaxActiveBlocksPerMultiprocessor(&per_cu, (const void*)fwd_kernel, 512, LDS_BYTES) != hipSuccess || per_cu < 1) {
            fprintf(stderr, "kernel_launch: occupancy query reports %d blocks per CU\n", per_cu); (void)hipGetLastError(); grid = -1; return; }
        grid = cus;
    }
    if (grid < 0) return;
    (void)hipMemsetAsync((char*)d_ws + WS_CTL, 0, CTL_ZERO_BYTES, stream);
    Args a{};
    for (int i = 0; i < 30; ++i) a.in[i] = (const float*)d_in[i];
    a.out = (float*)d_out; a.ws = (unsigned char*)d_ws;
    for (int li = 0; li < MK_N_LAUNCHES; ++li) {
        if (MK_N_LAUNCHES == NPHASE) { a.ph_lo = li; a.ph_hi = li + 1; a.li = 0; }
        else { a.ph_lo = (int)((long)NPHASE * li / MK_N_LAUNCHES); a.ph_hi = (int)((long)NPHASE * (li + 1) / MK_N_LAUNCHES); a.li = li; }
        hipLaunchKernelGGL(fwd_kernel, dim3(grid), dim3(512), LDS_BYTES, stream, a);
    }
}
```

Baseline: 3.123 ms.

## Add new attention kernel with exp2 softmax and triple-buffered V, plus misc kernel tweaks

Adds a new att2 attention unit, on by default via ATT_V=2. It folds log2(e) into the Q scale so softmax can use exp2, interleaves the K-fragment LDS reads with the QK^T MFMAs, packs P using permlane32_swap, and reads V with transposed LDS loads. The old attention path is reworked around a triple-buffered V ring with separate K and V prefetch, which needs more LDS. Other unrelated changes: ds_swizzle replaces shfl_xor in the reductions, the context DFT is rewritten as MFMA matmuls, the conv loop is register-tiled, kernel-argument pointers are copied by parallel loads, and waves_per_eu is pinned. This is a large mix of changes that carries correctness and LDS-occupancy risk.

Result: faster. 2.920 ms (-6.5%).

```diff
diff --git a/kernel.hip b/kernel.hip
--- a/kernel.hip
+++ b/kernel.hip
@@ -13,6 +13,9 @@
 typedef unsigned u32x2 __attribute__((ext_vector_type(2)));
 typedef unsigned u32x4 __attribute__((ext_vector_type(4)));
 
+#ifndef ATT_V
+#define ATT_V 2
+#endif
 #ifndef MK_N_LAUNCHES
 #define MK_N_LAUNCHES 1
 #endif
@@ -60,6 +63,7 @@
 
 typedef __bf16 bf16x2_t __attribute__((ext_vector_type(2)));
 __device__ __forceinline__ unsigned cvt2bf(float lo, float hi) { const f32x2 v = {lo, hi}; return __builtin_bit_cast(unsigned, __builtin_convertvector(v, bf16x2_t)); }
+template <int M> __device__ __forceinline__ float swz_xor(float v) { return __int_as_float(__builtin_amdgcn_ds_swizzle(__float_as_int(v), (M << 10) | 0x1f)); }
 __device__ __forceinline__ float bf2f(unsigned v) { return __uint_as_float(v << 16); }
 __device__ __forceinline__ float sigm(float x) { return 1.0f / (1.0f + __expf(-x)); }
 __host__ __device__ __forceinline__ int in_map(int n) {
@@ -128,7 +132,7 @@
 #pragma unroll
                     for (int bj = 0; bj < 2; ++bj) *(u32x4*)(dst + (size_t)(R0 + rr) * 256 + bj * 128 + cl) = pack8(acc[ai][bj][m][0], acc[ai][bj][m][1]); }
         } else if (pn <= 4) {
-            const bool isq = pn <= 2; bf16_t* dst = isq ? Q : K; const int rowbase = isq ? R0 : kv0, colbase = (isq ? pn - 1 : pn - 3) * 256; const float sc = isq ? 0.125f : 1.0f;
+            const bool isq = pn <= 2; bf16_t* dst = isq ? Q : K; const int rowbase = isq ? R0 : kv0, colbase = (isq ? pn - 1 : pn - 3) * 256; const float sc = isq ? (ATT_V == 2 ? 0.18033688011112042f : 0.125f) : 1.0f;
 #pragma unroll
             for (int ai = 0; ai < 2; ++ai)
 #pragma unroll
@@ -405,7 +409,7 @@
 }
 namespace att {
 constexpr int NW = 8, QBLK = 32, KVBLK = 64, LDQ = 512, LDO = KCAT;
-constexpr int SHM_V = 16384, SHM_K = 16384, SHM_ATTN = 2 * SHM_V + 2 * SHM_K + NW * 64 * 4;
+constexpr int SHM_V = 16384, SHM_K = 16384, SHM_ATTN = 3 * SHM_V + 2 * SHM_K + NW * 64 * 4;
 constexpr float THR = 8.f;
 #ifndef ATT_SDEPTH
 #define ATT_SDEPTH 1
@@ -483,54 +487,72 @@
   pv_one<0>(o[0], vb, pa0, pa1, pa2, pa3); pv_one<1>(o[1], vb, pa0, pa1, pa2, pa3); pv_one<2>(o[2], vb, pa0, pa1, pa2, pa3); pv_one<3>(o[3], vb, pa0, pa1, pa2, pa3);
 }
 
+template <int VAR>
 __device__ __forceinline__ void attn_unit(const bf16_t* __restrict__ Qb, const bf16_t* __restrict__ Kh, const bf16_t* __restrict__ Vh, int nkeys,
                                           bf16_t* __restrict__ Ob, float lam, float osc, const float* __restrict__ sg, char* lds, const int tid) {
   const int wid = __builtin_amdgcn_readfirstlane(tid >> 6), lane = tid & 63, r32 = lane & 31, hi = lane >> 5;
   const int comp = wid >> 2, qw = wid & 3, kcol = comp * 128;
-  char* V_lds = lds; char* K_lds = lds + 2 * SHM_V;
-  float* ws = (float*)(lds + 2 * SHM_V + 2 * SHM_K) + wid * 64; float* li_l = ws; float* al_l = ws + 32;
+  char* K_lds = lds; char* V_lds = lds + 2 * SHM_K;
+  float* ws = (float*)(lds + 2 * SHM_K + 3 * SHM_V) + wid * 64; float* li_l = ws; float* al_l = ws + 32;
   float m_reg = -1e30f, l_reg = 0; f32x16 o[4] = {}; bf16x8 qr[4];
   const bf16_t* Qw = Qb + (long)(qw * QBLK + r32) * LDQ + comp * 64 + hi * 8;
 #pragma unroll
   for (int d0 = 0; d0 < 4; ++d0) qr[d0] = *reinterpret_cast<const bf16x8*>(Qw + d0 * 16);
   const int sr = tid >> 4, sc = (tid & 15) * 8, vst0 = v_st(sr, sc), vst1 = v_st(32 + sr, sc);
   const int vb0 = (int)(uintptr_t)V_lds + v_rd_base(lane);
-  struct { bf16x8 vs0, vs1, ks0, ks1; } sr_[SDEPTH];
-#define SLOAD(i, k0) do { sr_[i].vs0 = *reinterpret_cast<const bf16x8*>(&Vh[(long)((k0) + sr) * LDQ + sc]); sr_[i].vs1 = *reinterpret_cast<const bf16x8*>(&Vh[(long)((k0) + 32 + sr) * LDQ + sc]); \
-    sr_[i].ks0 = *reinterpret_cast<const bf16x8*>(&Kh[(long)((k0) + sr) * LDQ + sc]); sr_[i].ks1 = *reinterpret_cast<const bf16x8*>(&Kh[(long)((k0) + 32 + sr) * LDQ + sc]); } while (0)
-#define SWRITE(b, i) do { *(bf16x8*)(V_lds + (b) * SHM_V + vst0) = sr_[i].vs0;          \
-    *(bf16x8*)(V_lds + (b) * SHM_V + vst1) = sr_[i].vs1; const int kc = sc * 2;               \
-    *(bf16x8*)(K_lds + (b) * SHM_K + KSWZ(sr, kc)) = sr_[i].ks0;                       \
-    *(bf16x8*)(K_lds + (b) * SHM_K + KSWZ(32 + sr, kc)) = sr_[i].ks1; } while (0)
-#define SWAIT() do { if constexpr (SDEPTH == 2) asm volatile("s_waitcnt vmcnt(4)" ::: "memory"); else asm volatile("s_waitcnt vmcnt(0)" ::: "memory"); } while (0)
+  bf16x8 sk0 = {}, sk1 = {}, sv0 = {}, sv1 = {};
+#define LOADK(t) do { if constexpr (!(VAR & 8)) { sk0 = *reinterpret_cast<const bf16x8*>(&Kh[(long)((t) * KVBLK + sr) * LDQ + sc]); sk1 = *reinterpret_cast<const bf16x8*>(&Kh[(long)((t) * KVBLK + 32 + sr) * LDQ + sc]); } } while (0)
+#define LOADV(t) do { if constexpr (!(VAR & 8)) { sv0 = *reinterpret_cast<const bf16x8*>(&Vh[(long)((t) * KVBLK + sr) * LDQ + sc]); sv1 = *reinterpret_cast<const bf16x8*>(&Vh[(long)((t) * KVBLK + 32 + sr) * LDQ + sc]); } } while (0)
+#define WRITEK(slot) do { if constexpr (!(VAR & 8)) { *(bf16x8*)(K_lds + (slot) * SHM_K + KSWZ(sr, sc * 2)) = sk0; *(bf16x8*)(K_lds + (slot) * SHM_K + KSWZ(32 + sr, sc * 2)) = sk1; } } while (0)
+#define WRITEV(off) do { if constexpr (!(VAR & 8)) { *(bf16x8*)(V_lds + (off) + vst0) = sv0; *(bf16x8*)(V_lds + (off) + vst1) = sv1; } } while (0)
+#define VMW() asm volatile("s_waitcnt vmcnt(0)" ::: "memory")
+#define QKT(P0, P1, KS) do { if constexpr (VAR & 4) { P0 = f32x16{}; P1 = f32x16{}; asm volatile("" : "+v"(P0), "+v"(P1)); } else qkt(P0, P1, KS, qr, r32, hi, kcol); } while (0)
+#define PSM(P0, P1, MN, AL) do { if constexpr (VAR & 1) { MN = m_reg; AL = 1.f; asm volatile("" : "+v"(P0), "+v"(P1)); } else partialSM(P0, P1, m_reg, MN, AL); } while (0)
+#define FSM(P0, P1, AL) do { if constexpr (VAR & 1) { asm volatile("" : "+v"(P0), "+v"(P1)); pa0 = __builtin_bit_cast(bf16x8, (f32x4){P0[0], P0[1], P0[2], P0[3]}); pa1 = __builtin_bit_cast(bf16x8, (f32x4){P0[4], P0[5], P0[6], P0[7]}); pa2 = __builtin_bit_cast(bf16x8, (f32x4){P1[0], P1[1], P1[2], P1[3]}); pa3 = __builtin_bit_cast(bf16x8, (f32x4){P1[4], P1[5], P1[6], P1[7]}); } else finishSM(P0, P1, AL, l_reg, pa0, pa1, pa2, pa3); } while (0)
+#define PV(OFF) do { if constexpr (VAR & 2) { asm volatile("" : "+v"(pa0), "+v"(pa1), "+v"(pa2), "+v"(pa3)); } else pv_d0(o, vb0 + (OFF), pa0, pa1, pa2, pa3); } while (0)
 #define RESC(a) do { if (__any((a) < 1.f)) { if (hi == 0) al_l[r32] = (a); asm volatile("s_waitcnt lgkmcnt(0)" ::: "memory"); \
     _Pragma("unroll") for (int d = 0; d < 4; ++d) _Pragma("unroll") for (int r = 0; r < 16; ++r) o[d][r] *= al_l[crow(r, hi)]; } } while (0)
   f32x16 pA0, pA1, pB0, pB1; float mnA, mnB, alA, alB; bf16x8 pa0, pa1, pa2, pa3; const int NT = nkeys / KVBLK;
-  constexpr int SE = 0, SO = SDEPTH - 1;
-  SLOAD(SE, 0); asm volatile("s_waitcnt vmcnt(0)" ::: "memory"); SWRITE(0, SE); __syncthreads();
-  qkt(pA0, pA1, K_lds, qr, r32, hi, kcol); partialSM(pA0, pA1, m_reg, mnA, alA);
-  SLOAD(SO, KVBLK); if constexpr (SDEPTH == 2) { if (2 < NT) SLOAD(SE, 2 * KVBLK); }
-  SWAIT(); SWRITE(1, SO); __syncthreads();
+  LOADK(0); VMW(); WRITEK(0); LOADK(1); LOADV(0);
+  __syncthreads();
+  if (comp == 1) __syncthreads();
+  VMW(); WRITEK(1); WRITEV(0);
+  SBAR(); QKT(pA0, pA1, K_lds); SBAR();
+  __syncthreads();
+  LOADK(2); LOADV(1); SBAR();
+  PSM(pA0, pA1, mnA, alA);
+  __syncthreads();
+  int va = 0, vb = SHM_V, vc = 2 * SHM_V;
   for (int j = 1; j + 1 < NT; j += 2) {
-    SBAR(); qkt(pB0, pB1, K_lds + SHM_K, qr, r32, hi, kcol);
-    finishSM(pA0, pA1, alA, l_reg, pa0, pa1, pa2, pa3); SBAR();
-    SLOAD(SO, (j + SDEPTH) * KVBLK); SBAR();
-    pv_d0(o, vb0, pa0, pa1, pa2, pa3); partialSM(pB0, pB1, m_reg, mnB, alB);
-    __syncthreads(); SWAIT(); SWRITE(0, SE);
-    RESC(alB); __syncthreads();
-    SBAR(); qkt(pA0, pA1, K_lds, qr, r32, hi, kcol);
-    finishSM(pB0, pB1, alB, l_reg, pa0, pa1, pa2, pa3); SBAR();
-    if (SDEPTH == 1 || j + 3 < NT) SLOAD(SE, (j + 1 + SDEPTH) * KVBLK); SBAR();
-    pv_d0(o, vb0 + SHM_V, pa0, pa1, pa2, pa3); partialSM(pA0, pA1, m_reg, mnA, alA);
-    __syncthreads(); SWAIT(); SWRITE(1, SO);
-    RESC(alA); __syncthreads();
+    VMW(); WRITEK(0); WRITEV(vb);
+    SBAR(); QKT(pB0, pB1, K_lds + SHM_K);
+    FSM(pA0, pA1, alA); SBAR();
+    __syncthreads();
+    LOADK(j + 2); LOADV(j + 1); SBAR();
+    PV(va); PSM(pB0, pB1, mnB, alB);
+    RESC(alB);
+    __syncthreads();
+    VMW(); WRITEK(1); WRITEV(vc);
+    SBAR(); QKT(pA0, pA1, K_lds);
+    FSM(pB0, pB1, alB); SBAR();
+    __syncthreads();
+    if (j + 3 < NT) LOADK(j + 3);
+    LOADV(j + 2); SBAR();
+    PV(vb); PSM(pA0, pA1, mnA, alA);
+    RESC(alA);
+    __syncthreads();
+    { const int t = va; va = vc; vc = vb; vb = t; }
   }
-  SBAR(); qkt(pB0, pB1, K_lds + SHM_K, qr, r32, hi, kcol);
-  finishSM(pA0, pA1, alA, l_reg, pa0, pa1, pa2, pa3); SBAR();
-  pv_d0(o, vb0, pa0, pa1, pa2, pa3); partialSM(pB0, pB1, m_reg, mnB, alB);
-  __syncthreads(); RESC(alB);
-  finishSM(pB0, pB1, alB, l_reg, pa0, pa1, pa2, pa3); SBAR();
-  pv_d0(o, vb0 + SHM_V, pa0, pa1, pa2, pa3);
+  VMW(); WRITEV(vb);
+  SBAR(); QKT(pB0, pB1, K_lds + SHM_K);
+  FSM(pA0, pA1, alA); SBAR();
+  __syncthreads();
+  PV(va); PSM(pB0, pB1, mnB, alB);
+  RESC(alB);
+  __syncthreads();
+  FSM(pB0, pB1, alB); SBAR();
+  PV(vb);
+  if (comp == 0) __syncthreads();
   if (hi == 0) li_l[r32] = l_reg; asm volatile("s_waitcnt lgkmcnt(0)" ::: "memory");
   float rli[16];
 #pragma unroll
@@ -552,7 +574,7 @@
       for (int d0 = 0; d0 < 4; ++d0) { const float v = o[d0][r] * rli[r] - lam * XO[crow(r, hi) * 128 + d0 * 32 + r32]; o[d0][r] = v; s += v * v; }
       ss[r] = s; }
 #pragma unroll
-    for (int r = 0; r < 16; ++r) { float s = ss[r]; s += __shfl_xor(s, 1); s += __shfl_xor(s, 2); s += __shfl_xor(s, 4); s += __shfl_xor(s, 8); s += __shfl_xor(s, 16);
+    for (int r = 0; r < 16; ++r) { float s = ss[r]; s += swz_xor<1>(s); s += swz_xor<2>(s); s += swz_xor<4>(s); s += swz_xor<8>(s); s += swz_xor<16>(s);
       ss[r] = osc / sqrtf(s * (1.0f / 128.0f) + EPS); }
     float gam[4];
 #pragma unroll
@@ -566,16 +588,213 @@
     asm volatile("s_waitcnt lgkmcnt(0)" ::: "memory");
 #pragma unroll
     for (int i = 0; i < 8; ++i) { const int row = i * 4 + (lane >> 4), ch = lane & 15; const u32x4 v = *(const u32x4*)(stg + row * 128 + ch * 8);
-      *(u32x4*)(Ob + (long)(qw * QBLK + row) * LDO + ch * 8) = v; }
+      if constexpr (VAR & 16) { asm volatile("" :: "v"(v.x), "v"(v.y), "v"(v.z), "v"(v.w)); } else *(u32x4*)(Ob + (long)(qw * QBLK + row) * LDO + ch * 8) = v; }
   }
   __syncthreads();
-#undef SLOAD
-#undef SWRITE
-#undef SWAIT
+#undef LOADK
+#undef LOADV
+#undef WRITEK
+#undef WRITEV
+#undef VMW
+#undef QKT
+#undef PSM
+#undef FSM
+#undef PV
 #undef RESC
 }
 #undef KSWZ
 #undef SBAR
+}
+namespace att2 {
+using att::crow; using att::v_st; using att::v_rd_base; using att::v_rd_off;
+constexpr int NW = 8, QBLK = 32, KVBLK = 64, LDQ = 512, LDO = KCAT, SHM_K = 16384, SHM_V = 16384;
+constexpr float THRL = 8.0f;
+typedef short v4i16_t __attribute__((ext_vector_type(4)));
+typedef __attribute__((address_space(3))) const char* lds_cptr;
+typedef __attribute__((address_space(3))) char* lds_ptr;
+#define SBAR() __builtin_amdgcn_sched_barrier(0)
+#define KSWZ(row, colB) ((row) * 256 + ((colB) ^ (((row) & 7) << 4)))
+__device__ __forceinline__ s16x4 vtr(lds_cptr p) { return __builtin_bit_cast(s16x4, __builtin_amdgcn_ds_read_tr16_b64_v4i16((__attribute__((address_space(3))) v4i16_t*)p)); }
+__device__ __forceinline__ bf16x8 ldk(lds_cptr p) { return *(const __attribute__((address_space(3))) bf16x8*)p; }
+#define MF(D, A, B, C) do { if constexpr (VAR & 4) { asm volatile("" : "+v"(D)); } else D = __builtin_amdgcn_mfma_f32_32x32x16_bf16(A, B, C, 0, 0, 0); } while (0)
+#define VF(L, H) (bf16x8){L[0], L[1], L[2], L[3], H[0], H[1], H[2], H[3]}
+
+template <int VAR>
+__device__ __forceinline__ void attn_unit(const bf16_t* __restrict__ Qb, const bf16_t* __restrict__ Kh, const bf16_t* __restrict__ Vh, int nkeys,
+                                          bf16_t* __restrict__ Ob, float lam, float osc, const float* __restrict__ sg, char* lds, const int tid) {
+  const int wid = __builtin_amdgcn_readfirstlane(tid >> 6), lane = tid & 63, r32 = lane & 31, hi = lane >> 5;
+  const int comp = wid >> 2, qw = wid & 3, kcol = comp * 128;
+  const lds_ptr L3 = (lds_ptr)(unsigned)(uintptr_t)lds;
+  float* ws = (float*)(lds + 2 * SHM_K + 3 * SHM_V) + wid * 64; float* li_l = ws; float* al_l = ws + 32;
+  float mhat = 0.f, l_reg = 0.f; f32x16 o[4] = {}; bf16x8 qr[4]; f32x16 negm = {};
+  const bf16_t* Qw = Qb + (long)(qw * QBLK + r32) * LDQ + comp * 64 + hi * 8;
+#pragma unroll
+  for (int d0 = 0; d0 < 4; ++d0) qr[d0] = *reinterpret_cast<const bf16x8*>(Qw + d0 * 16);
+  const int sr = tid >> 4, sc = (tid & 15) * 8;
+  const lds_ptr kw0 = L3 + KSWZ(sr, sc * 2), kw1 = L3 + KSWZ(32 + sr, sc * 2), vw0 = L3 + 2 * SHM_K + v_st(sr, sc), vw1 = L3 + 2 * SHM_K + v_st(32 + sr, sc);
+  lds_cptr kq[4];
+#pragma unroll
+  for (int d0 = 0; d0 < 4; ++d0) kq[d0] = L3 + r32 * 256 + ((kcol + d0 * 32 + hi * 16) ^ ((r32 & 7) << 4));
+  const lds_cptr vp0 = L3 + 2 * SHM_K + v_rd_base(lane);
+  bf16x8 sk0 = {}, sk1 = {}, sv0 = {}, sv1 = {};
+#define LOADK(t) do { if constexpr (!(VAR & 8)) { sk0 = *reinterpret_cast<const bf16x8*>(&Kh[(long)((t) * KVBLK + sr) * LDQ + sc]); sk1 = *reinterpret_cast<const bf16x8*>(&Kh[(long)((t) * KVBLK + 32 + sr) * LDQ + sc]); } } while (0)
+#define LOADV(t) do { if constexpr (!(VAR & 8)) { sv0 = *reinterpret_cast<const bf16x8*>(&Vh[(long)((t) * KVBLK + sr) * LDQ + sc]); sv1 = *reinterpret_cast<const bf16x8*>(&Vh[(long)((t) * KVBLK + 32 + sr) * LDQ + sc]); } } while (0)
+#define WRITEK(slot) do { if constexpr (!(VAR & 8)) { *(__attribute__((address_space(3))) bf16x8*)(kw0 + (slot) * SHM_K) = sk0; *(__attribute__((address_space(3))) bf16x8*)(kw1 + (slot) * SHM_K) = sk1; } } while (0)
+#define WRITEV(off) do { if constexpr (!(VAR & 8)) { *(__attribute__((address_space(3))) bf16x8*)(vw0 + (off)) = sv0; *(__attribute__((address_space(3))) bf16x8*)(vw1 + (off)) = sv1; } } while (0)
+#define VMW() asm volatile("s_waitcnt vmcnt(0)" ::: "memory")
+#define LB() do { if constexpr (!(VAR & 32)) __syncthreads(); } while (0)
+  f32x16 pA0, pA1, pB0, pB1; u32x4 pw0 = {}, pw1 = {}, pw2 = {}, pw3 = {}; const int NT = nkeys / KVBLK; bool resc = false;
+#define KF(KOFF, d0, half) ldk(kq[d0] + (KOFF) + 8192 * (half))
+#define PKA(P, B, A0, A1) do { if constexpr (!(VAR & 1)) { A0 = cvt2bf(P[B + 0], P[B + 1]); A1 = cvt2bf(P[B + 2], P[B + 3]); sacc += P[B + 0]; sacc += P[B + 1]; sacc += P[B + 2]; sacc += P[B + 3]; } } while (0)
+#define PKB(P, B, A0, A1, PW) do { if constexpr (!(VAR & 1)) { const unsigned b0_ = cvt2bf(P[B + 4], P[B + 5]), b1_ = cvt2bf(P[B + 6], P[B + 7]); \
+    auto r0_ = __builtin_amdgcn_permlane32_swap(A0, b0_, false, false); auto r1_ = __builtin_amdgcn_permlane32_swap(A1, b1_, false, false); \
+    PW = (u32x4){r0_[0], r1_[0], r0_[1], r1_[1]}; sacc += P[B + 4]; sacc += P[B + 5]; sacc += P[B + 6]; sacc += P[B + 7]; } } while (0)
+#define H1(C0, C1, P0, P1, KOFF, FIN) do { \
+    float sacc = 0.f; unsigned a0_ = 0, a1_ = 0; \
+    bf16x8 f0 = KF(KOFF, 0, 0), f1 = KF(KOFF, 0, 1), f2 = KF(KOFF, 1, 0); SBAR(); \
+    MF(C0, f0, qr[0], negm); { f0 = KF(KOFF, 1, 1); if (FIN) PKA(P0, 0, a0_, a1_); } SBAR(); \
+    MF(C1, f1, qr[0], negm); { f1 = KF(KOFF, 2, 0); if (FIN) PKB(P0, 0, a0_, a1_, pw0); } SBAR(); \
+    MF(C0, f2, qr[1], C0);   { f2 = KF(KOFF, 2, 1); if (FIN) PKA(P0, 8, a0_, a1_); } SBAR(); \
+    MF(C1, f0, qr[1], C1);   { f0 = KF(KOFF, 3, 0); if (FIN) PKB(P0, 8, a0_, a1_, pw1); } SBAR(); \
+    MF(C0, f1, qr[2], C0);   { f1 = KF(KOFF, 3, 1); if (FIN) PKA(P1, 0, a0_, a1_); } SBAR(); \
+    MF(C1, f2, qr[2], C1);   { if (FIN) PKB(P1, 0, a0_, a1_, pw2); } SBAR(); \
+    MF(C0, f0, qr[3], C0);   { if (FIN) PKA(P1, 8, a0_, a1_); } SBAR(); \
+    MF(C1, f1, qr[3], C1);   { if (FIN) PKB(P1, 8, a0_, a1_, pw3); } SBAR(); \
+    if (FIN) { auto rr_ = __builtin_amdgcn_permlane32_swap(__float_as_uint(sacc), __float_as_uint(sacc), false, false); l_reg += __uint_as_float(rr_[0]) + __uint_as_float(rr_[1]); } \
+  } while (0)
+#define VRD(VOFF, ks, d0, LO, HI) do { LO = vtr(vp0 + (VOFF) + v_rd_off(d0, ks, 0)); HI = vtr(vp0 + (VOFF) + v_rd_off(d0, ks, 1)); } while (0)
+#define PAF(k) __builtin_bit_cast(bf16x8, pw##k)
+#define MX3(a, b, c) ((VAR & 2) ? (a) : fmaxf(fmaxf((a), (b)), (c)))
+#define EX(X, i) do { if constexpr (!(VAR & 2)) X[i] = __builtin_amdgcn_exp2f(X[i]); } while (0)
+#define PIN2(X, Y) asm volatile("" : "+v"(X), "+v"(Y))
+#define H2(C0, C1, VOFF, DOPV, FIRST) do { \
+    s16x4 l0, h0, l1, h1, l2, h2; float ma, mb, rm; \
+    if (DOPV) { VRD(VOFF, 0, 0, l0, h0); VRD(VOFF, 0, 1, l1, h1); VRD(VOFF, 0, 2, l2, h2); } SBAR(); \
+    if (DOPV) { MF(o[0], PAF(0), VF(l0, h0), o[0]); VRD(VOFF, 0, 3, l0, h0); } ma = MX3(C0[0], C0[1], C1[0]); mb = MX3(C0[2], C0[3], C1[1]); ma = MX3(ma, C1[2], C1[3]); mb = MX3(mb, C0[4], C0[5]); SBAR(); \
+    if (DOPV) { MF(o[1], PAF(0), VF(l1, h1), o[1]); VRD(VOFF, 1, 0, l1, h1); } ma = MX3(ma, C0[6], C0[7]); mb = MX3(mb, C1[4], C1[5]); ma = MX3(ma, C1[6], C1[7]); mb = MX3(mb, C0[8], C0[9]); SBAR(); \
+    if (DOPV) { MF(o[2], PAF(0), VF(l2, h2), o[2]); VRD(VOFF, 1, 1, l2, h2); } ma = MX3(ma, C0[10], C0[11]); mb = MX3(mb, C1[8], C1[9]); ma = MX3(ma, C1[10], C1[11]); mb = MX3(mb, C0[12], C0[13]); SBAR(); \
+    if (DOPV) { MF(o[3], PAF(0), VF(l0, h0), o[3]); VRD(VOFF, 1, 2, l0, h0); } ma = MX3(ma, C0[14], C0[15]); mb = MX3(mb, C1[12], C1[13]); ma = MX3(ma, C1[14], C1[15]); rm = fmaxf(ma, mb); SBAR(); \
+    if (DOPV) { MF(o[0], PAF(1), VF(l1, h1), o[0]); VRD(VOFF, 1, 3, l1, h1); } \
+    { auto rr_ = __builtin_amdgcn_permlane32_swap(__float_as_uint(rm), __float_as_uint(rm), false, false); rm = fmaxf(__uint_as_float(rr_[0]), __uint_as_float(rr_[1])); } SBAR(); \
+    resc = false; \
+    if (FIRST || __builtin_expect(__any(rm > THRL), 0)) { const float dl = FIRST ? rm : fmaxf(rm, 0.f); mhat += dl; \
+      _Pragma("unroll") for (int r = 0; r < 16; ++r) { C0[r] -= dl; C1[r] -= dl; } \
+      _Pragma("unroll") for (int r = 0; r < 16; ++r) negm[r] = -mhat; \
+      if (!(FIRST)) { const float f = __builtin_amdgcn_exp2f(-dl); l_reg *= f; if (hi == 0) al_l[r32] = f; resc = true; } } \
+    SBAR(); \
+    if (DOPV) { MF(o[1], PAF(1), VF(l2, h2), o[1]); VRD(VOFF, 2, 0, l2, h2); } EX(C0, 0); EX(C0, 1); EX(C0, 2); PIN2(C0, C1); SBAR(); \
+    if (DOPV) { MF(o[2], PAF(1), VF(l0, h0), o[2]); VRD(VOFF, 2, 1, l0, h0); } EX(C0, 3); EX(C0, 4); EX(C0, 5); PIN2(C0, C1); SBAR(); \
+    if (DOPV) { MF(o[3], PAF(1), VF(l1, h1), o[3]); VRD(VOFF, 2, 2, l1, h1); } EX(C0, 6); EX(C0, 7); EX(C0, 8); PIN2(C0, C1); SBAR(); \
+    if (DOPV) { MF(o[0], PAF(2), VF(l2, h2), o[0]); VRD(VOFF, 2, 3, l2, h2); } EX(C0, 9); EX(C0, 10); EX(C0, 11); PIN2(C0, C1); SBAR(); \
+    if (DOPV) { MF(o[1], PAF(2), VF(l0, h0), o[1]); VRD(VOFF, 3, 0, l0, h0); } EX(C0, 12); EX(C0, 13); EX(C0, 14); PIN2(C0, C1); SBAR(); \
+    if (DOPV) { MF(o[2], PAF(2), VF(l1, h1), o[2]); VRD(VOFF, 3, 1, l1, h1); } EX(C0, 15); EX(C1, 0); EX(C1, 1); PIN2(C0, C1); SBAR(); \
+    if (DOPV) { MF(o[3], PAF(2), VF(l2, h2), o[3]); VRD(VOFF, 3, 2, l2, h2); } EX(C1, 2); EX(C1, 3); EX(C1, 4); PIN2(C0, C1); SBAR(); \
+    if (DOPV) { MF(o[0], PAF(3), VF(l0, h0), o[0]); VRD(VOFF, 3, 3, l0, h0); } EX(C1, 5); EX(C1, 6); EX(C1, 7); PIN2(C0, C1); SBAR(); \
+    if (DOPV) { MF(o[1], PAF(3), VF(l1, h1), o[1]); } EX(C1, 8); EX(C1, 9); EX(C1, 10); PIN2(C0, C1); SBAR(); \
+    if (DOPV) { MF(o[2], PAF(3), VF(l2, h2), o[2]); } EX(C1, 11); EX(C1, 12); EX(C1, 13); PIN2(C0, C1); SBAR(); \
+    if (DOPV) { MF(o[3], PAF(3), VF(l0, h0), o[3]); } EX(C1, 14); EX(C1, 15); PIN2(C0, C1); SBAR(); \
+    if (resc) { asm volatile("s_waitcnt lgkmcnt(0)" ::: "memory"); \
+      _Pragma("unroll") for (int d = 0; d < 4; ++d) _Pragma("unroll") for (int r = 0; r < 16; ++r) o[d][r] *= al_l[crow(r, hi)]; } \
+  } while (0)
+#define PVONLY(VOFF) do { _Pragma("unroll") for (int ks = 0; ks < 4; ++ks) _Pragma("unroll") for (int d0 = 0; d0 < 4; ++d0) { s16x4 l_, h_; VRD(VOFF, ks, d0, l_, h_); \
+      const bf16x8 pa_ = ks == 0 ? PAF(0) : ks == 1 ? PAF(1) : ks == 2 ? PAF(2) : PAF(3); MF(o[d0], pa_, VF(l_, h_), o[d0]); } } while (0)
+
+  LOADK(0); VMW(); WRITEK(0); LOADK(1); LOADV(0);
+  __syncthreads();
+  if (comp == 1) __syncthreads();
+  VMW(); WRITEK(1); WRITEV(0); SBAR();
+  H1(pA0, pA1, pB0, pB1, 0, false);
+  __syncthreads();
+  LOADK(2); LOADV(1); SBAR();
+  H2(pA0, pA1, 0, false, true);
+  __syncthreads();
+  int va = 0, vb = SHM_V, vc = 2 * SHM_V;
+  for (int j = 1; j + 1 < NT; j += 2) {
+    VMW(); WRITEK(0); WRITEV(vb); SBAR();
+    H1(pB0, pB1, pA0, pA1, SHM_K, true);
+    LB();
+    LOADK(j + 2); LOADV(j + 1); SBAR();
+    H2(pB0, pB1, va, true, false);
+    LB();
+    VMW(); WRITEK(1); WRITEV(vc); SBAR();
+    H1(pA0, pA1, pB0, pB1, 0, true);
+    LB();
+    if (j + 3 < NT) LOADK(j + 3);
+    LOADV(j + 2); SBAR();
+    H2(pA0, pA1, vb, true, false);
+    LB();
+    { const int t = va; va = vc; vc = vb; vb = t; }
+  }
+  VMW(); WRITEV(vb); SBAR();
+  H1(pB0, pB1, pA0, pA1, SHM_K, true);
+  __syncthreads();
+  H2(pB0, pB1, va, true, false);
+  __syncthreads();
+  { float sacc = 0.f; unsigned a0_ = 0, a1_ = 0;
+    PKA(pB0, 0, a0_, a1_); PKB(pB0, 0, a0_, a1_, pw0); PKA(pB0, 8, a0_, a1_); PKB(pB0, 8, a0_, a1_, pw1); PKA(pB1, 0, a0_, a1_); PKB(pB1, 0, a0_, a1_, pw2); PKA(pB1, 8, a0_, a1_); PKB(pB1, 8, a0_, a1_, pw3);
+    auto rr_ = __builtin_amdgcn_permlane32_swap(__float_as_uint(sacc), __float_as_uint(sacc), false, false); l_reg += __uint_as_float(rr_[0]) + __uint_as_float(rr_[1]); }
+  SBAR(); PVONLY(vb);
+  if (comp == 0) __syncthreads();
+  if (hi == 0) li_l[r32] = l_reg; asm volatile("s_waitcnt lgkmcnt(0)" ::: "memory");
+  float rli[16];
+#pragma unroll
+  for (int r = 0; r < 16; ++r) rli[r] = __builtin_amdgcn_rcpf(li_l[crow(r, hi)]);
+  __syncthreads();
+  float* XO = (float*)lds + qw * (32 * 128);
+  if (comp == 1) {
+#pragma unroll
+    for (int r = 0; r < 16; ++r)
+#pragma unroll
+      for (int d0 = 0; d0 < 4; ++d0) XO[crow(r, hi) * 128 + d0 * 32 + r32] = o[d0][r] * rli[r];
+  }
+  __syncthreads();
+  if (comp == 0) {
+    float ss[16];
+#pragma unroll
+    for (int r = 0; r < 16; ++r) { float s = 0.f;
+#pragma unroll
+      for (int d0 = 0; d0 < 4; ++d0) { const float v = o[d0][r] * rli[r] - lam * XO[crow(r, hi) * 128 + d0 * 32 + r32]; o[d0][r] = v; s += v * v; }
+      ss[r] = s; }
+#pragma unroll
+    for (int r = 0; r < 16; ++r) { float s = ss[r]; s += swz_xor<1>(s); s += swz_xor<2>(s); s += swz_xor<4>(s); s += swz_xor<8>(s); s += swz_xor<16>(s);
+      ss[r] = osc / sqrtf(s * (1.0f / 128.0f) + EPS); }
+    float gam[4];
+#pragma unroll
+    for (int d0 = 0; d0 < 4; ++d0) gam[d0] = sg[d0 * 32 + r32];
+    asm volatile("s_waitcnt lgkmcnt(0)" ::: "memory");
+    bf16_t* stg = (bf16_t*)XO;
+#pragma unroll
+    for (int r = 0; r < 16; ++r)
+#pragma unroll
+      for (int d0 = 0; d0 < 4; ++d0) stg[crow(r, hi) * 128 + d0 * 32 + r32] = (bf16_t)(cvt2bf(o[d0][r] * ss[r] * gam[d0], 0.f) & 0xffffu);
+    asm volatile("s_waitcnt lgkmcnt(0)" ::: "memory");
+#pragma unroll
+    for (int i = 0; i < 8; ++i) { const int row = i * 4 + (lane >> 4), ch = lane & 15; const u32x4 v = *(const u32x4*)(stg + row * 128 + ch * 8);
+      if constexpr (VAR & 16) { asm volatile("" :: "v"(v.x), "v"(v.y), "v"(v.z), "v"(v.w)); } else *(u32x4*)(Ob + (long)(qw * QBLK + row) * LDO + ch * 8) = v; }
+  }
+  __syncthreads();
+#undef LOADK
+#undef LOADV
+#undef WRITEK
+#undef WRITEV
+#undef VMW
+#undef LB
+#undef KF
+#undef PKA
+#undef PKB
+#undef H1
+#undef VRD
+#undef PAF
+#undef MX3
+#undef EX
+#undef PIN2
+#undef H2
+#undef PVONLY
+}
+#undef SBAR
+#undef KSWZ
+#undef MF
+#undef VF
 }
 typedef GAS unsigned gu32;
 #define RLX_AGENT __ATOMIC_RELAXED, __HIP_MEMORY_SCOPE_AGENT
@@ -653,9 +872,9 @@
     __syncthreads();
 }
 __device__ __forceinline__ float wave_sum(float v) {
-#pragma unroll
-    for (int o = 1; o < 64; o <<= 1) v += __shfl_xor(v, o);
-    return v;
+    v += swz_xor<1>(v); v += swz_xor<2>(v); v += swz_xor<4>(v); v += swz_xor<8>(v); v += swz_xor<16>(v);
+    auto rr = __builtin_amdgcn_permlane32_swap(__float_as_uint(v), __float_as_uint(v), false, false);
+    return __uint_as_float(rr[0]) + __uint_as_float(rr[1]);
 }
 __device__ __forceinline__ unsigned pk2(float lo, float hi) { return cvt2bf(lo, hi); }
 
@@ -814,29 +1033,35 @@
 }
 __device__ __forceinline__ void ctxdft_item(int item, const bf16_t* UF, bf16_t* ACAT, LAS unsigned char* lds, int tid, int wave, int lane) {
     const int b = item >> 4, g = (item >> 2) & 3, kc = item & 3;
-    LAS float* xs = (LAS float*)lds; LAS f32x2* Zs = (LAS f32x2*)(lds + 65536); LAS f32x2* w256 = (LAS f32x2*)(lds + 98304); LAS f32x2* w64 = (LAS f32x2*)(lds + 98304 + 2048);
-    for (int i = tid; i < 256 * 64; i += 512) { const int l = i >> 6, c = i & 63; xs[i] = bf2f(UF[(size_t)(ML + b * CTXL + l) * 256 + g * 64 + c]); }
-    if (tid < 256) { float s, c; sincospif((float)tid * (1.0f / 128.0f), &s, &c); w256[tid] = (f32x2){c, s}; }
-    if (tid < 64) { float s, c; sincospif((float)tid * (1.0f / 32.0f), &s, &c); w64[tid] = (f32x2){c, s}; }
-    __syncthreads();
-    float zr[8], zi[8];
-#pragma unroll
-    for (int j = 0; j < 8; ++j) { zr[j] = 0.f; zi[j] = 0.f; }
-    const int kb = 64 * kc + wave * 8;
-    for (int l = 0; l < 256; ++l) { const float x = xs[l * 64 + lane];
-#pragma unroll
-        for (int j = 0; j < 8; ++j) { const f32x2 cs = w256[((kb + j) * l) & 255]; zr[j] += x * cs.x; zi[j] -= x * cs.y; } }
-#pragma unroll
-    for (int j = 0; j < 8; ++j) Zs[(wave * 8 + j) * 64 + lane] = (f32x2){zr[j], zi[j]};
-    __syncthreads();
-    float y[8];
-#pragma unroll
-    for (int j = 0; j < 8; ++j) y[j] = 0.f;
-    for (int c = 0; c < 64; ++c) { const f32x2 cs = w64[(lane * c) & 63];
-#pragma unroll
-        for (int j = 0; j < 8; ++j) { const f32x2 z = Zs[(wave * 8 + j) * 64 + c]; y[j] += z.x * cs.x + z.y * cs.y; } }
-#pragma unroll
-    for (int j = 0; j < 8; ++j) ACAT[(size_t)(ML + b * CTXL + kb + j) * KCAT + g * 64 + lane] = (bf16_t)(pk2(y[j] * (1.0f / 128.0f), 0.f) & 0xffffu);
+    const int tr = wave >> 1, tc = wave & 1, r32 = lane & 31, hi = lane >> 5;
+    LAS unsigned char* Xt = lds;
+    LAS unsigned char* Zt = lds + 32768;
+#pragma unroll
+    for (int i = 0; i < 4; ++i) { const int q = tid + 512 * i, l = q >> 3, c8 = (q & 7) * 8;
+        const u32x4 v = *(const u32x4*)(UF + (size_t)(ML + b * CTXL + l) * 256 + g * 64 + c8);
+#pragma unroll
+        for (int e = 0; e < 8; ++e) { const unsigned w = v[e >> 1]; const int row = c8 + e; *(LAS bf16_t*)(Xt + row * 512 + ((((l >> 3) ^ (row & 7)) << 4) | ((l & 7) * 2))) = (bf16_t)((e & 1) ? (w >> 16) : (w & 0xffffu)); } }
+    __syncthreads();
+    f32x16 z = {};
+    const int R = 32 * tr + r32, kk = 64 * kc + (R & 63);
+#pragma unroll 4
+    for (int ks = 0; ks < 16; ++ks) { float av[8];
+#pragma unroll
+        for (int j = 0; j < 8; ++j) { const int l = 16 * ks + 8 * hi + j; float s, c; sincospif((float)((kk * l) & 255) * (1.0f / 128.0f), &s, &c); av[j] = (R < 64) ? c : -s; }
+        const int row = 32 * tc + r32, ch = (16 * ks + 8 * hi) >> 3;
+        const bf16x8 bx = *(const LAS bf16x8*)(Xt + row * 512 + ((ch ^ (row & 7)) << 4));
+        z = __builtin_amdgcn_mfma_f32_32x32x16_bf16(pack_bf8(av), bx, z, 0, 0, 0); }
+#pragma unroll
+    for (int r = 0; r < 16; ++r) { const int Rr = 32 * tr + crow_(r, hi); *(LAS bf16_t*)(Zt + SWZ(Rr & 63, ((Rr >> 6) * 64 + 32 * tc + r32) * 2)) = (bf16_t)(pk2(z[r], 0.f) & 0xffffu); }
+    __syncthreads();
+    if (wave < 4) { f32x16 y = {};
+#pragma unroll
+        for (int ks = 0; ks < 8; ++ks) { float bv[8];
+#pragma unroll
+            for (int j = 0; j < 8; ++j) { const int k = 16 * ks + 8 * hi + j, m = 32 * tc + r32; float s2, c2; sincospif((float)((m * (k & 63)) & 63) * (1.0f / 32.0f), &s2, &c2); bv[j] = (k < 64) ? c2 : s2; }
+            const bf16x8 ax = *(const LAS bf16x8*)(Zt + SWZ(32 * tr + r32, (16 * ks + 8 * hi) * 2)); y = __builtin_amdgcn_mfma_f32_32x32x16_bf16(ax, pack_bf8(bv), y, 0, 0, 0); }
+#pragma unroll
+        for (int r = 0; r < 16; ++r) { const int k = 64 * kc + 32 * tr + crow_(r, hi); ACAT[(size_t)(ML + b * CTXL + k) * KCAT + g * 64 + 32 * tc + r32] = (bf16_t)(pk2(y[r] * (1.0f / 128.0f), 0.f) & 0xffffu); } }
     __syncthreads();
 }
 
@@ -853,13 +1078,15 @@
 #pragma unroll
     for (int t = 0; t < 31; ++t) w[t] = cw[t * 256 + c];
     float acc[32]; const float bias = cb[c];
-#pragma unroll
-    for (int r = 0; r < 32; ++r) acc[r] = bias;
-    __syncthreads();
-#pragma unroll
-    for (int rr = 0; rr < 62; ++rr) { const float v = zt[(half * 32 + rr) * 256 + c];
-#pragma unroll
-        for (int r = 0; r < 32; ++r) { if (rr - r >= 0 && rr - r < 31) acc[r] += w[rr - r] * v; } }
+    __syncthreads();
+#pragma unroll
+    for (int r0 = 0; r0 < 32; r0 += 4) { float v[34];
+#pragma unroll
+        for (int i = 0; i < 34; ++i) v[i] = zt[(half * 32 + r0 + i) * 256 + c];
+        float a0 = bias, a1 = bias, a2 = bias, a3 = bias;
+#pragma unroll
+        for (int t = 0; t < 31; ++t) { a0 += w[t] * v[t]; a1 += w[t] * v[t + 1]; a2 += w[t] * v[t + 2]; a3 += w[t] * v[t + 3]; }
+        acc[r0] = a0; acc[r0 + 1] = a1; acc[r0 + 2] = a2; acc[r0 + 3] = a3; }
     __syncthreads();
 #pragma unroll
     for (int r = 0; r < 32; ++r) zt[(half * 32 + r) * 256 + c] = acc[r];
@@ -914,26 +1141,20 @@
 }
 constexpr int NPHASE = 22;
 struct Args { const float* in[30]; float* out; unsigned char* ws; int ph_lo, ph_hi, li, pad; };
-__global__ void __launch_bounds__(512, 2) fwd_kernel(Args args) {
+__global__ void __launch_bounds__(512, 2) __attribute__((amdgpu_waves_per_eu(2, 2))) fwd_kernel(Args args) {
     extern __shared__ __attribute__((aligned(16))) unsigned char lds[];
     LAS unsigned char* L = (LAS unsigned char*)lds;
     volatile LAS unsigned* MISC = (volatile LAS unsigned*)(L + MISC_OFF);
-    const int tid0 = threadIdx.x;
+    const int tid0 = threadIdx.x; const int wave0 = __builtin_amdgcn_readfirstlane(tid0 >> 6);
     const int G = gridDim.x, bx0 = blockIdx.x, vcu0 = (G % 8 == 0) ? (bx0 % 8) * (G / 8) + bx0 / 8 : bx0;
     const int NGW = G * 8;
     gu32* ctl = (gu32*)(args.ws + WS_CTL);
     for (int u = tid0; u < (LDS_BYTES - LDSCTL_OFF) / 4; u += 512) ((LAS unsigned*)(L + LDSCTL_OFF))[u] = 0u;
     __syncthreads();
     volatile LAS unsigned long long* PT = (volatile LAS unsigned long long*)(L + PT_OFF);
-    if (tid0 == 0) {
-#define PTW(i) PT[i] = (unsigned long long)args.in[i];
-        PTW(0) PTW(1) PTW(2) PTW(3) PTW(4) PTW(5) PTW(6) PTW(7) PTW(8) PTW(9) PTW(10) PTW(11) PTW(12) PTW(13) PTW(14) PTW(15) PTW(16) PTW(17) PTW(18) PTW(19)
-        PTW(20) PTW(21) PTW(22) PTW(23) PTW(24) PTW(25) PTW(26) PTW(27) PTW(28) PTW(29)
-#undef PTW
-        PT[30] = (unsigned long long)args.out; PT[31] = (unsigned long long)args.ws;
-    }
-    __syncthreads();
-#define FRESH() int tid = tid0, vcu = vcu0, bx = bx0; asm volatile("" : "+v"(tid), "+s"(vcu), "+s"(bx)); const int lane = tid & 63, wave = __builtin_amdgcn_readfirstlane(tid >> 6), gw = vcu * 8 + wave; (void)lane; (void)gw; (void)bx; \
+    if (tid0 < 32) PT[tid0] = ((const __attribute__((address_space(4))) unsigned long long*)__builtin_amdgcn_kernarg_segment_ptr())[tid0];
+    __syncthreads();
+#define FRESH() int tid, vcu = vcu0, bx = bx0; asm volatile("v_mbcnt_lo_u32_b32 %0, -1, 0\n\tv_mbcnt_hi_u32_b32 %0, -1, %0" : "=v"(tid)); tid += wave0 * 64; asm volatile("" : "+v"(tid), "+s"(vcu), "+s"(bx)); const int lane = tid & 63, wave = __builtin_amdgcn_readfirstlane(tid >> 6), gw = vcu * 8 + wave; (void)lane; (void)gw; (void)bx; \
     LAS float* scr = (LAS float*)(L + wave * 16384); (void)scr;
 #define PTR(i) ((const float*)(const GAS float*)ldptr(PT, (i)))
 #define OUTP ((float*)(GAS float*)ldptr(PT, 30))
@@ -1022,9 +1243,22 @@
                 int b, h, row0, nkeys;
                 if (u < 512) { const int x = (u & 255) >> 5, qb = (u & 31) + 32 * (u >> 8); b = x >> 2; h = x & 3; row0 = b * SEQ + qb * 128; nkeys = KVL; }
                 else { const int v = u - 512; b = v >> 3; h = (v >> 1) & 3; row0 = ML + b * CTXL + (v & 1) * 128; nkeys = CTXL; }
-                att::attn_unit(Qb + (size_t)row0 * 512 + h * 128, Kb + (size_t)b * KVL * 512 + h * 128, Vb + (size_t)b * KVL * 512 + h * 128, nkeys,
+#if ATT_V == 2
+                att2::attn_unit<0>(Qb + (size_t)row0 * 512 + h * 128,
+#else
+                att::attn_unit<0>(Qb + (size_t)row0 * 512 + h * 128,
+#endif
+                               Kb + (size_t)b * KVL * 512 + h * 128, Vb + (size_t)b * KVL * 512 + h * 128, nkeys,
                                ACAT + (size_t)row0 * KCAT + 256 + h * 128, lam, 1.0f - lam_init, PTR(13) + l * 128, (char*)lds, tid);
             }
+#if defined(ATT_PROBE)
+            int tid2 = tid, vcu2 = vcu; asm volatile("" : "+v"(tid2), "+s"(vcu2));
+            for (int u = vcu2; u < 512; u += G) {
+                const int x = (u & 255) >> 5, qb = (u & 31) + 32 * (u >> 8), b = x >> 2, h = x & 3, row0 = b * SEQ + qb * 128;
+                att2::attn_unit<ATT_PROBE>(Qb + (size_t)row0 * 512 + h * 128, Kb + (size_t)b * KVL * 512 + h * 128, Vb + (size_t)b * KVL * 512 + h * 128, KVL,
+                               Hb + (size_t)row0 * KCAT + 256 + h * 128, lam, 1.0f - lam_init, PTR(13) + l * 128, (char*)lds, tid2);
+            }
+#endif
             if (BOTH(pb + 3)) GRID_BAR();
         }
         for (int rep = 0; rep < NREP(5); ++rep) if (PH_EN(5) && IN(pb + 4)) { FRESH();
```
